# Performance work log

Hardware: AMD Instinct MI355X
Metric: run time of the kernel (lower is better)

The kernel has to match this reference:

```python
"""Hybrid autoregressive decoder trunk: DEPTH post-norm (DeepNorm) layers.
Each layer, with alpha = (2*DEPTH)^(1/4):
  x <- LN1(alpha*x + 0.5*SwiGLU_1(x))                         (macaron half-step FFN)
  p  = x @ W_in   (one combined projection, columns partitioned among head groups)
  x <- LN2(alpha*x + concat[RWKV7(p_A), MultiScalePool(p_B), NSA(p_C)] @ W_out)
  x <- LN3(alpha*x + 0.5*SwiGLU_2(x))                         (macaron half-step FFN)
All token mixers are causal. Input x: (BATCH, SEQ, D_MODEL) float32.
Output: (BATCH, SEQ, D_MODEL).
"""
import numpy as np
import jax
import jax.numpy as jnp
from jax import lax

D_MODEL = 2048
BATCH = 4
SEQ = 4096
DEPTH = 4

F32 = jnp.float32
HEAD_DIM = 64
D_MIX = D_MODEL
D_RWKV = (3 * D_MIX) // 8
D_POOL = D_MIX // 4
D_NSA = D_MIX - D_RWKV - D_POOL
RW_HEADS = D_RWKV // HEAD_DIM
RW_DECAY_LORA = 64
RW_A_LORA = 64
RW_GATE_LORA = 128
RW_GN_EPS = 64e-5
RW_COLS = 3 * D_RWKV + RW_DECAY_LORA + RW_A_LORA + RW_GATE_LORA
RW_SPLITS = (D_RWKV, 2 * D_RWKV, 3 * D_RWKV, 3 * D_RWKV + RW_DECAY_LORA,
             3 * D_RWKV + RW_DECAY_LORA + RW_A_LORA)
POOL_WINDOWS = (2, 4, 8, 16)
POOL_GROUP = D_POOL // 4
NSA_HEADS = D_NSA // HEAD_DIM
NSA_KV_HEADS = 3
NSA_GQA = NSA_HEADS // NSA_KV_HEADS
NSA_KV = NSA_KV_HEADS * HEAD_DIM
NSA_COLS = D_NSA + 6 * NSA_KV + 3 * NSA_HEADS
NSA_SPLITS = (D_NSA, D_NSA + NSA_KV, D_NSA + 2 * NSA_KV, D_NSA + 3 * NSA_KV,
              D_NSA + 4 * NSA_KV, D_NSA + 5 * NSA_KV, D_NSA + 6 * NSA_KV)
CMP_BLOCK = 32
CMP_STRIDE = 16
CMP_HIDDEN = 256
SEL_BLOCK = 64
SEL_TOPK = 16
FORCE_SCORE = 1e9
WINDOW = 512
Q_BLOCK = 128
SEL_Q_CHUNK = 64
ROPE_THETA = 500000.0
ROPE_DIM = HEAD_DIM // 4
D_FF = ((8 * D_MODEL // 3 + 127) // 128) * 128
IN_COLS = RW_COLS + D_POOL + NSA_COLS
ALPHA = (2 * DEPTH) ** 0.25
BETA = (8 * DEPTH) ** -0.25
LN_EPS = 1e-5


def layer_norm(x, g, b):
    xf = x.astype(F32)
    mu = xf.mean(-1, keepdims=True)
    var = jnp.square(xf - mu).mean(-1, keepdims=True)
    return ((xf - mu) * lax.rsqrt(var + LN_EPS) * g + b).astype(x.dtype)


def swiglu(x, w_up, w_down):
    a, b = jnp.split(x @ w_up, 2, axis=-1)
    return (jax.nn.silu(a) * b) @ w_down


def token_shift(t):
    return jnp.pad(t[:, :-1], ((0, 0), (1, 0), (0, 0)))


def partial_rope(x, pos):
    half = ROPE_DIM // 2
    inv_freq = ROPE_THETA ** (-jnp.arange(half, dtype=F32) / half)
    ang = pos.astype(F32)[:, None] * inv_freq
    cos, sin = jnp.cos(ang)[:, None, :], jnp.sin(ang)[:, None, :]
    x1, x2, xp = x[..., :half], x[..., half:ROPE_DIM], x[..., ROPE_DIM:]
    rot = jnp.concatenate([x1 * cos - x2 * sin, x2 * cos + x1 * sin], axis=-1)
    return jnp.concatenate([rot.astype(x.dtype), xp], axis=-1)


def masked_softmax(s, mask):
    s = jnp.where(mask, s.astype(F32), -jnp.inf)
    m = jnp.max(s, axis=-1, keepdims=True)
    m = jnp.where(jnp.isfinite(m), m, 0.0)
    e = jnp.where(mask, jnp.exp(s - m), 0.0)
    return e / jnp.maximum(e.sum(-1, keepdims=True), jnp.finfo(F32).tiny)


def rwkv7_mix(p, mu, w0, w2, a0, a2, g2, k_k, k_a, r_k, gn_g, gn_b):
    """RWKV-7 time mixing. p: (B, S, RW_COLS) -> (B, S, D_RWKV)."""
    B, S, _ = p.shape
    dt = p.dtype
    p = p + (token_shift(p) - p) * mu
    r, k, v, wl, al, gl = jnp.split(p, RW_SPLITS, axis=-1)
    w = -jax.nn.softplus(-(w0 + jnp.tanh(wl) @ w2).astype(F32)) - 0.5
    decay = jnp.exp(-jnp.exp(w))
    a = jax.nn.sigmoid((a0 + al @ a2).astype(F32))
    g = jax.nn.sigmoid(gl) @ g2

    def heads(t):
        return t.astype(F32).reshape(B, S, RW_HEADS, HEAD_DIM)

    kk = heads(k * k_k)
    kk = kk / jnp.maximum(jnp.linalg.norm(kk, axis=-1, keepdims=True), 1e-12)
    k_mod = k.astype(F32) * (1.0 + (a - 1.0) * k_a)
    r_h, k_h, v_h, w_h, a_h = heads(r), heads(k_mod), heads(v), heads(decay), heads(a)

    def step(state, inp):
        r_t, w_t, k_t, v_t, kk_t, a_t = inp
        sa = jnp.einsum('bhvk,bhk->bhv', state, kk_t)
        state = (state * w_t[:, :, None, :]
                 - sa[..., None] * (kk_t * a_t)[:, :, None, :]
                 + v_t[..., :, None] * k_t[..., None, :])
        return state, jnp.einsum('bhvk,bhk->bhv', state, r_t)

    xs = tuple(jnp.moveaxis(t, 1, 0) for t in (r_h, w_h, k_h, v_h, kk, a_h))
    state0 = jnp.zeros((B, RW_HEADS, HEAD_DIM, HEAD_DIM), F32)
    _, y = lax.scan(step, state0, xs)
    y = jnp.moveaxis(y, 0, 1)
    ym = y.mean(-1, keepdims=True)
    yv = jnp.square(y - ym).mean(-1, keepdims=True)
    y = ((y - ym) * lax.rsqrt(yv + RW_GN_EPS)).reshape(B, S, D_RWKV) * gn_g + gn_b
    bonus = (jnp.sum(r_h * k_h * r_k, axis=-1, keepdims=True) * v_h).reshape(B, S, D_RWKV)
    return ((y + bonus) * g).astype(dt)


def pool_mix(p, pool_w, pool_b, pool_scale):
    """Causal multi-scale pooling. p: (B, S, D_POOL) -> (B, S, D_POOL)."""
    B, S, _ = p.shape
    n_g = len(POOL_WINDOWS)
    pf = p.astype(F32).reshape(B, S, n_g, POOL_GROUP)
    cs = jnp.cumsum(pf, axis=1)
    t1 = jnp.arange(1, S + 1, dtype=F32)
    pooled = []
    for gi, win in enumerate(POOL_WINDOWS):
        c = cs[:, :, gi]
        lagged = jnp.pad(c, ((0, 0), (win, 0), (0, 0)))[:, :S]
        count = jnp.minimum(t1, float(win))[None, :, None]
        pooled.append((c - lagged) / count - pf[:, :, gi])
    z = jnp.stack(pooled, axis=2)
    z = jnp.einsum('bsgc,gcd->bsgd', z, pool_w) + pool_b.reshape(n_g, POOL_GROUP)
    z = z * pool_scale.reshape(n_g, POOL_GROUP)
    return z.reshape(B, S, D_POOL).astype(p.dtype)


def compress(blocks, pe, w1, w2):
    h = jnp.einsum('bnlhd,ldf->bnhf', blocks + pe[:, None, :], w1)
    return jax.nn.gelu(h) @ w2


def nsa_mix(p, pos, cmp_pe_k, cmp_pe_v, cmp_k_w1, cmp_k_w2, cmp_v_w1, cmp_v_w2, gate_b):
    """Native sparse attention. p: (B, S, NSA_COLS) -> (B, S, D_NSA)."""
    B, S, _ = p.shape
    dt = p.dtype
    q, kc, vc, ks, vs, kw, vw, gl = jnp.split(p, NSA_SPLITS, axis=-1)
    kv_shape = (B, S, NSA_KV_HEADS, HEAD_DIM)
    q = partial_rope(q.reshape(B, S, NSA_HEADS, HEAD_DIM), pos)
    q = q.reshape(B, S, NSA_KV_HEADS, NSA_GQA, HEAD_DIM) * (HEAD_DIM ** -0.5)
    kc, vc, vs, vw = (t.reshape(kv_shape) for t in (kc, vc, vs, vw))
    ks = partial_rope(ks.reshape(kv_shape), pos)
    kw = partial_rope(kw.reshape(kv_shape), pos)
    gates = jax.nn.sigmoid((gl + gate_b).astype(F32)).reshape(B, S, NSA_KV_HEADS, NSA_GQA, 3)

    n_cmp = (S - CMP_BLOCK) // CMP_STRIDE + 1
    cmp_start = np.arange(n_cmp) * CMP_STRIDE
    cmp_idx = cmp_start[:, None] + np.arange(CMP_BLOCK)[None, :]
    cmp_end = cmp_start + CMP_BLOCK - 1
    k_cmp = compress(kc[:, cmp_idx], cmp_pe_k, cmp_k_w1, cmp_k_w2)
    v_cmp = compress(vc[:, cmp_idx], cmp_pe_v, cmp_v_w1, cmp_v_w2)
    k_cmp = partial_rope(k_cmp, jnp.asarray(cmp_end))
    s_cmp = jnp.einsum('bshgd,bnhd->bshgn', q, k_cmp)
    mask_cmp = (jnp.asarray(cmp_end)[None, :] <= pos[:, None])[None, :, None, None, :]
    p_cmp = masked_softmax(s_cmp, mask_cmp)
    o_cmp = jnp.einsum('bshgn,bnhd->bshgd', p_cmp.astype(dt), v_cmp)

    n_sel = S // SEL_BLOCK
    k_sel = min(SEL_TOPK, n_sel)
    sel_start = np.arange(n_sel) * SEL_BLOCK
    overlap = np.clip(np.minimum(cmp_start[:, None] + CMP_BLOCK, sel_start[None, :] + SEL_BLOCK)
                      - np.maximum(cmp_start[:, None], sel_start[None, :]), 0, None) / CMP_BLOCK
    imp = jnp.einsum('bshgn,nj->bshj', p_cmp, jnp.asarray(overlap, F32))
    blk = jnp.arange(n_sel)[None, :]
    cur = (pos // SEL_BLOCK)[:, None]
    forced = (blk == 0) | (blk == cur) | (blk == cur - 1)
    score = jnp.where(forced[None, :, None, :], FORCE_SCORE, imp)
    score = jnp.where((blk <= cur)[None, :, None, :], score, -jnp.inf)
    top_val, top_idx = lax.top_k(score, k_sel)
    top_ok = top_val > -jnp.inf
    ks_blk = ks.reshape(B, n_sel, SEL_BLOCK, NSA_KV_HEADS, HEAD_DIM).transpose(0, 3, 1, 2, 4)
    vs_blk = vs.reshape(B, n_sel, SEL_BLOCK, NSA_KV_HEADS, HEAD_DIM).transpose(0, 3, 1, 2, 4)
    nc = S // SEL_Q_CHUNK
    b_ix = jnp.arange(B)[:, None, None, None]
    h_ix = jnp.arange(NSA_KV_HEADS)[None, None, :, None]
    tok = jnp.arange(SEL_BLOCK)

    def chunk_first(t):
        return jnp.moveaxis(t.reshape(B, nc, SEL_Q_CHUNK, *t.shape[2:]), 1, 0)

    def sel_chunk(args):
        qc, idx, ok, qpos = args
        kg = ks_blk[b_ix, h_ix, idx]
        vg = vs_blk[b_ix, h_ix, idx]
        kpos = idx[..., None] * SEL_BLOCK + tok
        mask = ok[..., None] & (kpos <= qpos[None, :, None, None, None])
        s = jnp.einsum('bchgd,bchkld->bchgkl', qc, kg)
        pr = masked_softmax(s.reshape(*s.shape[:4], -1), mask.reshape(*mask.shape[:3], 1, -1))
        return jnp.einsum('bchgn,bchnd->bchgd', pr.astype(dt),
                          vg.reshape(*vg.shape[:3], -1, HEAD_DIM))

    o_sel = lax.map(sel_chunk, (chunk_first(q), chunk_first(top_idx), chunk_first(top_ok),
                                pos.reshape(nc, SEL_Q_CHUNK)))
    o_sel = jnp.moveaxis(o_sel, 0, 1).reshape(B, S, NSA_KV_HEADS, NSA_GQA, HEAD_DIM)

    n_qb = S // Q_BLOCK
    span = WINDOW + Q_BLOCK
    win_idx = np.arange(n_qb)[:, None] * Q_BLOCK + np.arange(span)[None, :]
    pad = ((0, 0), (WINDOW, 0), (0, 0), (0, 0))
    kb = jnp.pad(kw, pad)[:, win_idx]
    vb = jnp.pad(vw, pad)[:, win_idx]
    kpos = (win_idx - WINDOW)[:, None, :]
    qpos = np.arange(S).reshape(n_qb, Q_BLOCK)[:, :, None]
    mask_w = (kpos >= 0) & (kpos <= qpos) & (kpos > qpos - WINDOW)
    qb = q.reshape(B, n_qb, Q_BLOCK, NSA_KV_HEADS, NSA_GQA, HEAD_DIM)
    s_w = jnp.einsum('bnqhgd,bnkhd->bnhgqk', qb, kb)
    p_w = masked_softmax(s_w, jnp.asarray(mask_w)[None, :, None, None])
    o_win = jnp.einsum('bnhgqk,bnkhd->bnqhgd', p_w.astype(dt), vb)
    o_win = o_win.reshape(B, S, NSA_KV_HEADS, NSA_GQA, HEAD_DIM)

    o = gates[..., 0:1] * o_cmp + gates[..., 1:2] * o_sel + gates[..., 2:3] * o_win
    return o.reshape(B, S, D_NSA).astype(dt)


def setup_inputs(seed: int = 0) -> dict:
    key = jax.random.key(seed)
    keys = iter(jax.random.split(key, 48))
    L = DEPTH

    def nrm(shape, scale):
        return scale * jax.random.normal(next(keys), shape, F32)

    def unif(shape, lo, hi):
        return jax.random.uniform(next(keys), shape, F32, lo, hi)

    return {
        "x": nrm((BATCH, SEQ, D_MODEL), 1.0),
        "ffn1_w_up": nrm((L, D_MODEL, 2 * D_FF), D_MODEL ** -0.5),
        "ffn1_w_down": nrm((L, D_FF, D_MODEL), BETA * D_FF ** -0.5),
        "ln1_g": 1.0 + nrm((L, D_MODEL), 0.02),
        "ln1_b": nrm((L, D_MODEL), 0.02),
        "w_in": nrm((L, D_MODEL, IN_COLS), D_MODEL ** -0.5),
        "rw_mu": unif((L, RW_COLS), 0.0, 1.0),
        "rw_w0": unif((L, D_RWKV), -6.0, -1.0),
        "rw_w2": nrm((L, RW_DECAY_LORA, D_RWKV), RW_DECAY_LORA ** -0.5),
        "rw_a0": nrm((L, D_RWKV), 0.1),
        "rw_a2": nrm((L, RW_A_LORA, D_RWKV), RW_A_LORA ** -0.5),
        "rw_g2": nrm((L, RW_GATE_LORA, D_RWKV), RW_GATE_LORA ** -0.5),
        "rw_k_k": 0.85 + nrm((L, D_RWKV), 0.02),
        "rw_k_a": 1.0 + nrm((L, D_RWKV), 0.02),
        "rw_r_k": nrm((L, RW_HEADS, HEAD_DIM), 0.1),
        "rw_gn_g": 1.0 + nrm((L, D_RWKV), 0.02),
        "rw_gn_b": nrm((L, D_RWKV), 0.02),
        "pool_w": nrm((L, len(POOL_WINDOWS), POOL_GROUP, POOL_GROUP), POOL_GROUP ** -0.5),
        "pool_b": nrm((L, D_POOL), 0.02),
        "pool_scale": 1.0 + nrm((L, D_POOL), 0.1),
        "nsa_cmp_pe_k": nrm((L, CMP_BLOCK, HEAD_DIM), 0.02),
        "nsa_cmp_pe_v": nrm((L, CMP_BLOCK, HEAD_DIM), 0.02),
        "nsa_cmp_k_w1": nrm((L, CMP_BLOCK, HEAD_DIM, CMP_HIDDEN), (CMP_BLOCK * HEAD_DIM) ** -0.5),
        "nsa_cmp_k_w2": nrm((L, CMP_HIDDEN, HEAD_DIM), CMP_HIDDEN ** -0.5),
        "nsa_cmp_v_w1": nrm((L, CMP_BLOCK, HEAD_DIM, CMP_HIDDEN), (CMP_BLOCK * HEAD_DIM) ** -0.5),
        "nsa_cmp_v_w2": nrm((L, CMP_HIDDEN, HEAD_DIM), CMP_HIDDEN ** -0.5),
        "nsa_gate_b": nrm((L, 3 * NSA_HEADS), 0.1),
        "w_out": nrm((L, D_MIX, D_MODEL), BETA * D_MIX ** -0.5),
        "ln2_g": 1.0 + nrm((L, D_MODEL), 0.02),
        "ln2_b": nrm((L, D_MODEL), 0.02),
        "ffn2_w_up": nrm((L, D_MODEL, 2 * D_FF), D_MODEL ** -0.5),
        "ffn2_w_down": nrm((L, D_FF, D_MODEL), BETA * D_FF ** -0.5),
        "ln3_g": 1.0 + nrm((L, D_MODEL), 0.02),
        "ln3_b": nrm((L, D_MODEL), 0.02),
    }


def reference(x, ffn1_w_up, ffn1_w_down, ln1_g, ln1_b, w_in, rw_mu, rw_w0, rw_w2, rw_a0,
              rw_a2, rw_g2, rw_k_k, rw_k_a, rw_r_k, rw_gn_g, rw_gn_b, pool_w, pool_b,
              pool_scale, nsa_cmp_pe_k, nsa_cmp_pe_v, nsa_cmp_k_w1, nsa_cmp_k_w2,
              nsa_cmp_v_w1, nsa_cmp_v_w2, nsa_gate_b, w_out, ln2_g, ln2_b, ffn2_w_up,
              ffn2_w_down, ln3_g, ln3_b):
    pos = jnp.arange(x.shape[1])
    for l in range(DEPTH):
        x = layer_norm(ALPHA * x + 0.5 * swiglu(x, ffn1_w_up[l], ffn1_w_down[l]), ln1_g[l], ln1_b[l])
        p = x @ w_in[l]
        p_rw, p_pool, p_nsa = jnp.split(p, (RW_COLS, RW_COLS + D_POOL), axis=-1)
        y_rw = rwkv7_mix(p_rw, rw_mu[l], rw_w0[l], rw_w2[l], rw_a0[l], rw_a2[l], rw_g2[l],
                         rw_k_k[l], rw_k_a[l], rw_r_k[l], rw_gn_g[l], rw_gn_b[l])
        y_pool = pool_mix(p_pool, pool_w[l], pool_b[l], pool_scale[l])
        y_nsa = nsa_mix(p_nsa, pos, nsa_cmp_pe_k[l], nsa_cmp_pe_v[l], nsa_cmp_k_w1[l],
                        nsa_cmp_k_w2[l], nsa_cmp_v_w1[l], nsa_cmp_v_w2[l], nsa_gate_b[l])
        y = jnp.concatenate([y_rw, y_pool, y_nsa], axis=-1) @ w_out[l]
        x = layer_norm(ALPHA * x + y, ln2_g[l], ln2_b[l])
        x = layer_norm(ALPHA * x + 0.5 * swiglu(x, ffn2_w_up[l], ffn2_w_down[l]), ln3_g[l], ln3_b[l])
    return x
```

## Files before the change

### kernel.hip

```cpp
#include <hip/hip_runtime.h>
#include <cstdio>
#include <cstdint>
namespace pg8 {
#define PG8_LAS __attribute__((address_space(3)))
typedef unsigned short bf16_t;
typedef short bf16x8 __attribute__((ext_vector_type(8)));
typedef float f32x4 __attribute__((ext_vector_type(4)));
typedef unsigned u32x4 __attribute__((ext_vector_type(4)));
constexpr int BM = 256, BK = 64, HALF = 128, HTB = HALF * BK * 2  , STAGE_BYTES = 8 * HTB, NXCD = 8, WGM = 8;

__host__ __device__ __forceinline__ int lds_byte(int r, int c) { const int st = (r >> 4) * 2 + (c >> 5), rr = r & 15, cc = c & 31, ob = rr * 64 + cc * 2; return st * 1024 + (ob ^ (((ob >> 9) & 1) << 5)); }
__host__ __device__ __forceinline__ void stage_rc(int b, int& R, int& C) { const int st = b / 1024, sb = b % 1024, swz = sb ^ (((sb >> 9) & 1) << 5); R = (st >> 1) * 16 + swz / 64; C = (st & 1) * 32 + (swz % 64) / 2; }
__host__ __device__ __forceinline__ int perm32(int rho) { const int n = rho >> 4, i = rho & 15; return 8 * (i >> 2) + 4 * n + (i & 3); }

struct Unit { int pm, pn; };
struct Gemm { const bf16_t* A; const bf16_t* Bt; int M, N, K; };

struct StaticOrder {
    int nM, nN, nwg, G, c;
    __host__ __device__ void init(int M, int N, int G_, int c_) { nM = M / BM; nN = N / BM; nwg = nM * nN; G = G_; c = c_; }
    __host__ __device__ bool next(int i, Unit& u) const {
        const long L = (long)i * G + c; if (L >= nwg) return false;
        int wgid = (int)L; { const int q = nwg / NXCD, r = nwg % NXCD, xcd = wgid % NXCD, off = wgid / NXCD; wgid = (xcd < r ? xcd * (q + 1) : r * (q + 1) + (xcd - r) * q) + off; }
        const int nig = WGM * nN, gid = wgid / nig, fm = gid * WGM, gsz = (nM - fm) < WGM ? (nM - fm) : WGM;
        u.pm = fm + ((wgid % nig) % gsz); u.pn = (wgid % nig) / gsz; return true;
    }
    __device__ __forceinline__ void a_ready(const Unit&) const {}
    __device__ __forceinline__ void done(const Unit&) const {}
};

__device__ __forceinline__ unsigned cvt_pk_bf16(float lo, float hi) { unsigned r; asm volatile("v_cvt_pk_bf16_f32 %0, %1, %2" : "=v"(r) : "v"(lo), "v"(hi)); return r; }
typedef float f32x2 __attribute__((ext_vector_type(2)));
constexpr int A_MT = 16384, A_DM = 2048, A_GWBW = 12 * A_MT * 2, A_GWN = 27136, A_LNGB = A_GWBW + 4 * 2 * A_GWN;
#define PG8_GAS __attribute__((address_space(1)))
template <class T> __device__ __forceinline__ PG8_GAS T* uni_ptr(T* p) { const unsigned long long v = (unsigned long long)p; const unsigned lo = __builtin_amdgcn_readfirstlane((unsigned)v), hi = __builtin_amdgcn_readfirstlane((unsigned)(v >> 32)); return (PG8_GAS T*)(((unsigned long long)hi << 32) | lo); }
__device__ __forceinline__ f32x2 ln_stats(const float* aux, int q, int row) { const f32x2 s = *(const f32x2*)(aux + ((size_t)q * A_MT + row) * 2); const float mean = s.x * (1.0f / A_DM);
    const float var = s.y * (1.0f / A_DM) - mean * mean; return (f32x2){mean, 1.0f / sqrtf(var + 1e-5f)}; }
struct EpiSwiGLU {
    static constexpr bool PERM = true, AFTER_DRAIN = false;
    bf16_t* H; int ldh; const float* aux; int q, gwo;
    __device__ __forceinline__ void operator()(const f32x4 (&acc)[2][2][4][2], const Unit& u, int wr, int wc, int fr, int fq, PG8_LAS unsigned char* xl) const {
        const int row0 = u.pm * BM + wr * 64 + fr, col0 = u.pn * HALF + wc * 32 + 8 * fq;
        const float* gwa = aux + A_GWBW + gwo + col0; const float* stp = aux + ((size_t)(q < 0 ? 0 : q) * A_MT + row0) * 2;
        f32x4 ga[2], gb[2], ba[2], bb[2]; f32x2 sr[8];
#pragma unroll
        for (int n = 0; n < 2; ++n) { ga[n] = (f32x4){0.f, 0.f, 0.f, 0.f}; gb[n] = ga[n]; ba[n] = ga[n]; bb[n] = ga[n]; }
#pragma unroll
        for (int k = 0; k < 8; ++k) sr[k] = (f32x2){0.f, (float)A_DM * (1.0f - 1e-5f)};
        if (q >= 0) {
#pragma unroll
            for (int n = 0; n < 2; ++n) { ga[n] = *(const f32x4*)(gwa + 4 * n); gb[n] = *(const f32x4*)(gwa + 5504 + 4 * n); ba[n] = *(const f32x4*)(gwa + A_GWN + 4 * n); bb[n] = *(const f32x4*)(gwa + A_GWN + 5504 + 4 * n); }
#pragma unroll
            for (int k = 0; k < 8; ++k) sr[k] = *(const f32x2*)(stp + ((k >> 2) * HALF + (k & 3) * 16) * 2);
        }
        asm volatile("" ::: "memory");
#pragma unroll
        for (int ai = 0; ai < 2; ++ai)
#pragma unroll
            for (int m = 0; m < 4; ++m) { const int row = row0 + ai * HALF + m * 16; bf16_t* rowp = H + (size_t)row * ldh + col0;
                const float mean = sr[ai * 4 + m].x * (1.0f / A_DM), rstd = 1.0f / sqrtf(sr[ai * 4 + m].y * (1.0f / A_DM) - mean * mean + 1e-5f);
                float hv[8];
#pragma unroll
                for (int n = 0; n < 2; ++n) {
#pragma unroll
                    for (int i = 0; i < 4; ++i) { const float a = (acc[ai][0][m][n][i] - mean * ga[n][i]) * rstd + ba[n][i], b = (acc[ai][1][m][n][i] - mean * gb[n][i]) * rstd + bb[n][i];
                        const float e = __builtin_amdgcn_exp2f(a * -1.44269504089f); hv[n * 4 + i] = a * __builtin_amdgcn_rcpf(1.0f + e) * b; } }
                u32x4 w; w.x = cvt_pk_bf16(hv[0], hv[1]); w.y = cvt_pk_bf16(hv[2], hv[3]); w.z = cvt_pk_bf16(hv[4], hv[5]); w.w = cvt_pk_bf16(hv[6], hv[7]);
                *(u32x4*)rowp = w; asm volatile("" ::: "memory"); }
    }
};
struct EpiResid {
    static constexpr bool PERM = false, AFTER_DRAIN = false;
    const float* X; float* Y; bf16_t* YB; int ldc; float alpha, s; int qp, qn;
    __device__ __forceinline__ void operator()(const f32x4 (&acc)[2][2][4][2], const Unit& u, int wr, int wc, int fr, int fq, PG8_LAS unsigned char* xl) const {
        const int urow0 = __builtin_amdgcn_readfirstlane(u.pm * BM + wr * 64), ucol0 = __builtin_amdgcn_readfirstlane(u.pn * BM + wc * 32); const unsigned lob = (unsigned)(fr * ldc + 4 * fq) * 4u;
        float al_ = alpha, sc_ = s; asm volatile("" : "+s"(al_), "+s"(sc_));
        const PG8_GAS float* Xu = uni_ptr(X); PG8_GAS float* Yu = uni_ptr(Y); PG8_GAS bf16_t* YBu = uni_ptr(YB);
        PG8_GAS float* aux = Yu + (size_t)A_MT * A_DM; const PG8_GAS float* lng = aux + A_LNGB + (size_t)(qp < 0 ? 0 : qp) * 2 * A_DM + ucol0 + 4 * fq; const PG8_GAS float* lnb = lng + A_DM;
        PG8_LAS float* wl = (PG8_LAS float*)(xl + (wr * 4 + wc) * 2048); PG8_LAS float* wacc = wl + 256;
#pragma unroll
        for (int e = 0; e < 2; ++e) { const int k = 2 * fq + e, j = 16 * k + fr; f32x2 st = {0.f, 1.f};
            if (qp >= 0) { const f32x2 sr = *(const PG8_GAS f32x2*)(aux + ((size_t)qp * A_MT + urow0 + (k >> 2) * HALF + (k & 3) * 16 + fr) * 2); const float mean = sr.x * (1.0f / A_DM);
                st.x = mean; st.y = 1.0f / sqrtf(sr.y * (1.0f / A_DM) - mean * mean + 1e-5f); }
            *(PG8_LAS f32x2*)(wl + 2 * j) = st; *(PG8_LAS f32x2*)(wacc + 2 * j) = (f32x2){0.f, 0.f}; }
        asm volatile("s_waitcnt lgkmcnt(0)" ::: "memory");
#pragma unroll
        for (int c = 0; c < 4; ++c) { const int ai = c >> 1, bj = c & 1;
            f32x4 gv[2], bv[2];
#pragma unroll
            for (int n = 0; n < 2; ++n) { gv[n] = (f32x4){1.f, 1.f, 1.f, 1.f}; bv[n] = (f32x4){0.f, 0.f, 0.f, 0.f}; }
            if (qp >= 0) {
#pragma unroll
                for (int n = 0; n < 2; ++n) { gv[n] = *(const PG8_GAS f32x4*)(lng + bj * HALF + n * 16); bv[n] = *(const PG8_GAS f32x4*)(lnb + bj * HALF + n * 16); } }
            f32x4 xv[4][2];
#pragma unroll
            for (int m = 0; m < 4; ++m) { int ur = urow0 + ai * HALF + m * 16; asm volatile("" : "+s"(ur));
#pragma unroll
                for (int n = 0; n < 2; ++n) xv[m][n] = *(const PG8_GAS f32x4*)((const PG8_GAS char*)(Xu + (size_t)ur * ldc + ucol0 + bj * HALF + n * 16) + lob); }
            asm volatile("" ::: "memory");
#pragma unroll
            for (int m = 0; m < 4; ++m) { int ur = urow0 + ai * HALF + m * 16; asm volatile("" : "+s"(ur)); const size_t uoff = (size_t)ur * ldc + ucol0 + bj * HALF;
                const int j = 16 * (ai * 4 + m) + fr; const f32x2 st = *(const PG8_LAS f32x2*)(wl + 2 * j); float p1 = 0.f, p2 = 0.f;
#pragma unroll
                for (int n = 0; n < 2; ++n) {
                    const f32x4 x = (xv[m][n] - st.x) * st.y * gv[n] + bv[n];
                    const f32x4 y = x * al_ + acc[ai][bj][m][n] * sc_;
                    *(PG8_GAS f32x4*)((PG8_GAS char*)(Yu + uoff + n * 16) + lob) = y;
                    typedef unsigned u32x2_ __attribute__((ext_vector_type(2))); u32x2_ wb; wb.x = cvt_pk_bf16(y.x, y.y); wb.y = cvt_pk_bf16(y.z, y.w); *(PG8_GAS u32x2_*)((PG8_GAS char*)(YBu + uoff + n * 16) + (lob >> 1)) = wb;
                    p1 += (y.x + y.y) + (y.z + y.w); p2 += (y.x * y.x + y.y * y.y) + (y.z * y.z + y.w * y.w); }
                __hip_atomic_fetch_add(wacc + 2 * j, p1, __ATOMIC_RELAXED, __HIP_MEMORY_SCOPE_WORKGROUP); __hip_atomic_fetch_add(wacc + 2 * j + 1, p2, __ATOMIC_RELAXED, __HIP_MEMORY_SCOPE_WORKGROUP); }
            asm volatile("" ::: "memory"); }
        asm volatile("s_waitcnt lgkmcnt(0)" ::: "memory");
#pragma unroll
        for (int e = 0; e < 2; ++e) { const int k = 2 * fq + e, j = 16 * k + fr; const f32x2 t = *(const PG8_LAS f32x2*)(wacc + 2 * j);
            PG8_GAS float* sp = aux + ((size_t)qn * A_MT + urow0 + (k >> 2) * HALF + (k & 3) * 16 + fr) * 2;
            __hip_atomic_fetch_add(sp, t.x, __ATOMIC_RELAXED, __HIP_MEMORY_SCOPE_AGENT); __hip_atomic_fetch_add(sp + 1, t.y, __ATOMIC_RELAXED, __HIP_MEMORY_SCOPE_AGENT); }
        asm volatile("s_waitcnt lgkmcnt(0)" ::: "memory");
    }
};
struct EpiF32 {
    static constexpr bool PERM = false, AFTER_DRAIN = false;
    float* C; int ldc; const float* aux; int q, gwo;
    __device__ __forceinline__ void operator()(const f32x4 (&acc)[2][2][4][2], const Unit& u, int wr, int wc, int fr, int fq, PG8_LAS unsigned char* xl) const {
        const int row0 = u.pm * BM + wr * 64 + fr, col0 = u.pn * BM + wc * 32 + 4 * fq;
        const float* gw = aux + A_GWBW + gwo + col0; const float* stp = aux + ((size_t)q * A_MT + row0) * 2;
        f32x4 g4[2][2], b4[2][2]; f32x2 sr[8];
#pragma unroll
        for (int bj = 0; bj < 2; ++bj)
#pragma unroll
            for (int n = 0; n < 2; ++n) { g4[bj][n] = *(const f32x4*)(gw + bj * HALF + n * 16); b4[bj][n] = *(const f32x4*)(gw + A_GWN + bj * HALF + n * 16); }
#pragma unroll
        for (int k = 0; k < 8; ++k) sr[k] = *(const f32x2*)(stp + ((k >> 2) * HALF + (k & 3) * 16) * 2);
        asm volatile("" ::: "memory");
#pragma unroll
        for (int ai = 0; ai < 2; ++ai)
#pragma unroll
            for (int m = 0; m < 4; ++m) { const int row = row0 + ai * HALF + m * 16; float* rowp = C + (size_t)row * ldc + col0;
                const float mean = sr[ai * 4 + m].x * (1.0f / A_DM), rstd = 1.0f / sqrtf(sr[ai * 4 + m].y * (1.0f / A_DM) - mean * mean + 1e-5f);
#pragma unroll
                for (int bj = 0; bj < 2; ++bj)
#pragma unroll
                    for (int n = 0; n < 2; ++n) *(f32x4*)(rowp + bj * HALF + n * 16) = (acc[ai][bj][m][n] - g4[bj][n] * mean) * rstd + b4[bj][n];
                asm volatile("" ::: "memory"); }
    }
};

template <class Epi, class Sched, bool ALIGN_EPI = false, bool SP2 = false>
__device__ __forceinline__ void gemm_phase(PG8_LAS unsigned char* lds, const Gemm g, const Sched& S, const Epi& E) {
    int tid_ = threadIdx.x; asm volatile("" : "+v"(tid_));
    const int tid = tid_, wid = __builtin_amdgcn_readfirstlane(tid >> 6), lane = tid & 63, wr = wid >> 2, wc = wid & 3, fr = lane & 15, fq = lane >> 4;
    const int K = g.K, nt = K / BK;
    unsigned voffA[2], voffB[2];
#pragma unroll
    for (int i = 0; i < 2; ++i) { int R, C; stage_rc(tid * 16 + i * 8192, R, C); const int Rb = Epi::PERM ? ((R & ~31) + perm32(R & 31)) : R;
        voffA[i] = (unsigned)(R * K + C) * 2u; voffB[i] = (unsigned)(Rb * K + C) * 2u; }
    const size_t kstep = (size_t)(BK * 2);
    const size_t hstep = (size_t)HALF * K * 2;
    const size_t tstep = 2 * hstep;
    const unsigned ldsw = (unsigned)wid * 1024u;
    const int aoff = lds_byte(wr * 64 + fr, fq * 8), boff = lds_byte(wc * 32 + fr, fq * 8);
#define PG8_SA(b, h) (((b) * 2 + (h)) * HTB)
#define PG8_SB(b, h) ((4 + (b) * 2 + (h)) * HTB)
#define PG8_STAGE(bufoff, gbase, voff) do { _Pragma("unroll") for (int _i = 0; _i < 2; ++_i) \
        __builtin_amdgcn_global_load_lds((const unsigned*)((const char*)(gbase) + (voff)[_i]), (PG8_LAS unsigned*)(lds + (bufoff) + ldsw + _i * 8192), 16, 0, 0); } while (0)
#define PG8_LDA(dst, b, h) do { _Pragma("unroll") for (int m = 0; m < 4; ++m) _Pragma("unroll") for (int k = 0; k < 2; ++k) dst[m][k] = *(const PG8_LAS bf16x8*)(lds + PG8_SA(b, h) + aoff + m * 2048 + k * 1024); } while (0)
#define PG8_LDB(dst, b, h) do { _Pragma("unroll") for (int n = 0; n < 2; ++n) _Pragma("unroll") for (int k = 0; k < 2; ++k) dst[n][k] = *(const PG8_LAS bf16x8*)(lds + PG8_SB(b, h) + boff + n * 2048 + k * 1024); } while (0)
#define PG8_MMA(ai, bj, At, Bt) do { __builtin_amdgcn_s_setprio(1); _Pragma("unroll") for (int m = 0; m < 4; ++m) _Pragma("unroll") for (int n = 0; n < 2; ++n) _Pragma("unroll") for (int k = 0; k < 2; ++k) \
        acc[ai][bj][m][n] = __builtin_amdgcn_mfma_f32_16x16x32_bf16(Bt[n][k], At[m][k], acc[ai][bj][m][n], 0, 0, 0); __builtin_amdgcn_s_setprio(0); } while (0)
#define PG8_WAIT_V(n) asm volatile("s_waitcnt vmcnt(" #n ")" ::: "memory")
#define PG8_WAIT_L(n) asm volatile("s_waitcnt lgkmcnt(" #n ")" ::: "memory")
#define PG8_BAR __builtin_amdgcn_s_barrier()
#define PG8_SCHED __builtin_amdgcn_sched_barrier(0)
    Unit cur, nxt; int ui = 0;
    if (!S.next(0, cur)) return;
    f32x4 acc[2][2][4][2];
#pragma unroll
    for (int a = 0; a < 2; ++a)
#pragma unroll
        for (int b = 0; b < 2; ++b)
#pragma unroll
            for (int m = 0; m < 4; ++m)
#pragma unroll
                for (int n = 0; n < 2; ++n) acc[a][b][m][n] = (f32x4){0.f, 0.f, 0.f, 0.f};
    bf16x8 At[4][2], B0[2][2], B1[2][2];
    const char* cA = (const char*)g.A + (size_t)cur.pm * tstep; const char* cB = (const char*)g.Bt + (size_t)cur.pn * tstep;
    S.a_ready(cur);
    if constexpr (SP2) {
        PG8_STAGE(PG8_SB(0, 0), cB, voffB); PG8_STAGE(PG8_SB(0, 1), cB + hstep, voffB); PG8_STAGE(PG8_SA(0, 0), cA, voffA); PG8_STAGE(PG8_SA(0, 1), cA + hstep, voffA);
        if (wr == 1) PG8_BAR;
        PG8_WAIT_V(2); PG8_BAR;
        PG8_STAGE(PG8_SB(1, 0), cB + kstep, voffB); PG8_STAGE(PG8_SA(1, 0), cA + kstep, voffA); PG8_STAGE(PG8_SB(1, 1), cB + hstep + kstep, voffB);
        PG8_WAIT_V(6); PG8_BAR;
    } else {
        PG8_STAGE(PG8_SB(0, 0), cB, voffB); PG8_STAGE(PG8_SA(0, 0), cA, voffA); PG8_STAGE(PG8_SB(0, 1), cB + hstep, voffB); PG8_STAGE(PG8_SA(0, 1), cA + hstep, voffA);
        if (wr == 1) PG8_BAR;
        PG8_WAIT_V(4); PG8_BAR;
        PG8_STAGE(PG8_SB(1, 0), cB + kstep, voffB); PG8_STAGE(PG8_SA(1, 0), cA + kstep, voffA); PG8_STAGE(PG8_SB(1, 1), cB + hstep + kstep, voffB);
        PG8_WAIT_V(6); PG8_BAR;
    }
    for (;;) {
        const bool has_next = S.next(ui + 1, nxt);
        const char* nA = has_next ? (const char*)g.A + (size_t)nxt.pm * tstep : cA; const char* nB = has_next ? (const char*)g.Bt + (size_t)nxt.pn * tstep : cB;
        for (int t = 0; t < nt; t += 2) {
            const bool last = (t == nt - 2);
            const char* a1 = cA + (size_t)(t + 1) * kstep;
            const char* a2 = last ? nA : cA + (size_t)(t + 2) * kstep; const char* b2 = last ? nB : cB + (size_t)(t + 2) * kstep;
            const char* a3 = a2 + kstep; const char* b3 = b2 + kstep;
            if (last && has_next) S.a_ready(nxt);
            if constexpr (SP2) {
            PG8_LDB(B0, 0, 0); PG8_LDB(B1, 0, 1); PG8_SCHED; PG8_LDA(At, 0, 0); PG8_STAGE(PG8_SA(1, 1), a1 + hstep, voffA);
            PG8_WAIT_V(8); PG8_WAIT_L(0); PG8_BAR; PG8_MMA(0, 0, At, B0); PG8_MMA(0, 1, At, B1); PG8_BAR; PG8_SCHED;
            PG8_LDA(At, 0, 1); PG8_STAGE(PG8_SB(0, 0), b2, voffB); PG8_STAGE(PG8_SB(0, 1), b2 + hstep, voffB); PG8_STAGE(PG8_SA(0, 0), a2, voffA);
            PG8_WAIT_V(8); PG8_WAIT_L(0); PG8_BAR; PG8_MMA(1, 0, At, B0); PG8_MMA(1, 1, At, B1); PG8_BAR; PG8_SCHED;
            PG8_LDB(B0, 1, 0); PG8_LDB(B1, 1, 1); PG8_SCHED; PG8_LDA(At, 1, 0); PG8_STAGE(PG8_SA(0, 1), a2 + hstep, voffA);
            PG8_WAIT_V(8); PG8_WAIT_L(0); PG8_BAR; PG8_MMA(0, 0, At, B0); PG8_MMA(0, 1, At, B1); PG8_BAR; PG8_SCHED;
            PG8_LDA(At, 1, 1); PG8_STAGE(PG8_SB(1, 0), b3, voffB); PG8_STAGE(PG8_SB(1, 1), b3 + hstep, voffB); PG8_STAGE(PG8_SA(1, 0), a3, voffA);
            PG8_WAIT_V(8); PG8_WAIT_L(0); PG8_BAR; PG8_MMA(1, 0, At, B0); PG8_MMA(1, 1, At, B1); PG8_BAR; PG8_SCHED;
            } else {
            PG8_LDB(B0, 0, 0); PG8_SCHED; PG8_LDA(At, 0, 0); PG8_STAGE(PG8_SA(1, 1), a1 + hstep, voffA);
            PG8_WAIT_L(8); PG8_BAR; PG8_WAIT_L(0); PG8_MMA(0, 0, At, B0); PG8_BAR; PG8_SCHED;
            PG8_LDB(B1, 0, 1); PG8_STAGE(PG8_SB(0, 0), b2, voffB);
            PG8_BAR; PG8_WAIT_L(0); PG8_MMA(0, 1, At, B1); PG8_BAR;
            PG8_LDA(At, 0, 1); PG8_STAGE(PG8_SA(0, 0), a2, voffA);
            PG8_BAR; PG8_WAIT_L(0); PG8_MMA(1, 0, At, B0); PG8_BAR; PG8_SCHED;
            PG8_STAGE(PG8_SB(0, 1), b2 + hstep, voffB);
            PG8_WAIT_V(6); PG8_BAR; PG8_MMA(1, 1, At, B1); PG8_BAR;
            PG8_LDB(B0, 1, 0); PG8_SCHED; PG8_LDA(At, 1, 0); PG8_STAGE(PG8_SA(0, 1), a2 + hstep, voffA);
            PG8_WAIT_L(8); PG8_BAR; PG8_WAIT_L(0); PG8_MMA(0, 0, At, B0); PG8_BAR; PG8_SCHED;
            PG8_LDB(B1, 1, 1); PG8_STAGE(PG8_SB(1, 0), b3, voffB);
            PG8_BAR; PG8_WAIT_L(0); PG8_MMA(0, 1, At, B1); PG8_BAR;
            PG8_LDA(At, 1, 1); PG8_STAGE(PG8_SA(1, 0), a3, voffA);
            PG8_BAR; PG8_WAIT_L(0); PG8_MMA(1, 0, At, B0); PG8_BAR; PG8_SCHED;
            PG8_STAGE(PG8_SB(1, 1), b3 + hstep, voffB);
            PG8_WAIT_V(6); PG8_BAR; PG8_MMA(1, 1, At, B1); PG8_BAR;
            }
        }
        if constexpr (ALIGN_EPI) { if (wr == 0) PG8_BAR; }
        if constexpr (!Epi::AFTER_DRAIN) { E(acc, cur, wr, wc, fr, fq, lds + STAGE_BYTES); S.done(cur); }
        if (!has_next) break;
#pragma unroll
        for (int a = 0; a < 2; ++a)
#pragma unroll
            for (int b = 0; b < 2; ++b)
#pragma unroll
                for (int m = 0; m < 4; ++m)
#pragma unroll
                    for (int n = 0; n < 2; ++n) acc[a][b][m][n] = (f32x4){0.f, 0.f, 0.f, 0.f};
        cur = nxt; cA = nA; cB = nB; ++ui;
        if constexpr (ALIGN_EPI) { if (wr == 1) PG8_BAR; }
    }
    PG8_WAIT_V(0);
    if constexpr (!ALIGN_EPI) { if (wr == 0) PG8_BAR; }
    PG8_BAR;
    if constexpr (Epi::AFTER_DRAIN) { E.fused(acc, cur, wr, wc, fr, fq, lds, wid, lane); S.done(cur); }
#undef PG8_SA
#undef PG8_SB
#undef PG8_STAGE
#undef PG8_LDA
#undef PG8_LDB
#undef PG8_MMA
#undef PG8_WAIT_V
#undef PG8_WAIT_L
#undef PG8_BAR
#undef PG8_SCHED
}
}

constexpr int NWAVES = 8, NTHR = 512;
constexpr int NB = 4, SEQ = 4096, DM = 2048, MTOK = NB * SEQ, NLAYER = 4;
constexpr int DFF = 5504, NUP = 2 * DFF;
constexpr int INC = 5028, INP = 5120;
constexpr int DRW = 768, RWC = 2560, PO_POOL = 2560, DPOOL = 512, PO_NSA = 3072;
constexpr int PO_Q = PO_NSA, PO_KC = PO_NSA + 768, PO_VC = PO_KC + 192, PO_KS = PO_VC + 192, PO_VS = PO_KS + 192, PO_KW = PO_VS + 192, PO_VW = PO_KW + 192, PO_GL = PO_VW + 192;
static_assert(PO_GL + 36 == INC, "W_in column map");
constexpr int NCMP = 255, NCMPP = 256;
constexpr float ALPHA = 1.6817928305074290f;
constexpr float LN_EPS = 1e-5f, GN_EPS = 64e-5f;
constexpr int NPH = 1 + 14 * NLAYER;

constexpr size_t MiB = 1u << 20;
constexpr size_t WS_CTL = 0, CTL_ZERO_BYTES = 1 * MiB;
constexpr size_t WS_ROPE = 1 * MiB;
constexpr size_t WS_KC = 2 * MiB, WS_VC = 2 * MiB + 512 * 1024;
constexpr size_t WS_SC = 3 * MiB;
constexpr size_t WS_WUP1 = 8 * MiB, WS_WDN1 = 51 * MiB, WS_WIN = WS_WDN1 + 21 * MiB + 512 * 1024, WS_WOUT = WS_WIN + 20 * MiB, WS_WUP2 = WS_WOUT + 8 * MiB, WS_WDN2 = WS_WUP2 + 43 * MiB;
constexpr size_t WS_XB = 165 * MiB;
static_assert(WS_WDN2 + (size_t)DM * DFF * 2 <= WS_XB, "weights map");
constexpr size_t WS_CAT = 229 * MiB;
constexpr size_t WS_QR = 293 * MiB;
constexpr size_t WS_KS = 317 * MiB, WS_KW = 323 * MiB, WS_VS = 329 * MiB, WS_VW = 335 * MiB;
constexpr size_t WS_P = 341 * MiB;
constexpr size_t WS_H = 661 * MiB;
constexpr size_t WS_Y = 833 * MiB;
constexpr size_t WS_SV = WS_H;
constexpr size_t SV_STRIDE = 48 * MiB;
static_assert(WS_SV + 6 * SV_STRIDE <= WS_Y + 128 * MiB, "scan overlay");
constexpr size_t WS_G = 961 * MiB, WS_YS = 1009 * MiB;
constexpr size_t WS_VST = 1057 * MiB, WS_VWT = 1063 * MiB;
constexpr size_t WS_VCT = 6 * MiB;
constexpr size_t WS_SW = 1069 * MiB;
constexpr size_t WS_W2T = WS_SW, WS_A2T = WS_W2T + 768 * 64 * 2, WS_G2T = WS_A2T + 768 * 64 * 2, WS_PWT = WS_G2T + 768 * 128 * 2;
constexpr size_t WS_W1T = WS_PWT + 4 * 128 * 128 * 2, WS_W2CT = WS_W1T + 2 * 256 * 2048 * 2, WS_CBIAS = WS_W2CT + 2 * 64 * 256 * 2;
constexpr size_t WS_SPREC = 1073 * MiB;
constexpr size_t SPREC_BYTES = 15360, WS_YR = WS_SPREC + (size_t)NB * 12 * 256 * SPREC_BYTES + MiB;
constexpr int GWN = NUP + INP + NUP;
constexpr size_t WS_AUX = WS_YR + 128 * MiB;
constexpr size_t AUX_ST = 0, AUX_GWBW = AUX_ST + (size_t)12 * MTOK * 2 * 4, AUX_ZERO_BYTES = AUX_GWBW + (size_t)NLAYER * 2 * GWN * 4, AUX_LNGB = (AUX_ZERO_BYTES + 255) & ~(size_t)255;
constexpr size_t WS_END = WS_AUX + AUX_LNGB + (size_t)12 * 2 * DM * 4 + MiB;
static_assert(WS_CBIAS + 2 * 256 * 4 <= WS_END, "small weights map");

constexpr int LDS_SCRATCH = 147456;
constexpr int LDS_BYTES = LDS_SCRATCH + 1024, MISC_OFF = LDS_SCRATCH + 320;

#define GAS __attribute__((address_space(1)))
#define LAS __attribute__((address_space(3)))
typedef unsigned short bf16;
typedef float f32x4 __attribute__((ext_vector_type(4)));
typedef float f32x2 __attribute__((ext_vector_type(2)));
typedef unsigned u32x4 __attribute__((ext_vector_type(4)));
typedef unsigned u32x2 __attribute__((ext_vector_type(2)));
#define LDS_WAIT() asm volatile("s_waitcnt lgkmcnt(0)" ::: "memory")
__device__ __forceinline__ unsigned f2bf(float f) { unsigned u = __builtin_bit_cast(unsigned, f); return (u + 0x7fffu + ((u >> 16) & 1u)) >> 16; }
__device__ __forceinline__ unsigned pk2(float lo, float hi) { return f2bf(lo) | (f2bf(hi) << 16); }
__device__ __forceinline__ float bf2f(unsigned short b) { return __builtin_bit_cast(float, ((unsigned)b) << 16); }
__device__ __forceinline__ float wave_sum(float v) {
#pragma unroll
    for (int o = 1; o < 64; o <<= 1) v += __shfl_xor(v, o);
    return v;
}
__device__ __forceinline__ float wave_max(float v) {
#pragma unroll
    for (int o = 1; o < 64; o <<= 1) v = fmaxf(v, __shfl_xor(v, o));
    return v;
}
__device__ __forceinline__ float sigmoidf_(float x) { return 1.0f / (1.0f + expf(-x)); }
template <int CTRL> __device__ __forceinline__ float dpp_f(float v) { return __builtin_bit_cast(float, __builtin_amdgcn_update_dpp(0, __builtin_bit_cast(int, v), CTRL, 0xF, 0xF, true)); }
__device__ __forceinline__ float row16_sum(float v) {
    v += dpp_f<0xB1>(v); v += dpp_f<0x4E>(v); v += dpp_f<0x141>(v); v += dpp_f<0x140>(v); return v;
}

#define XB_TMO      128
#define XB_XCNT(j)  (256  + 64 * (j))
#define XB_XSUB(j)  (1280 + 64 * (j))
#define XB_XGEN(j)  (2304 + 64 * (j))
#define XB_TOP      3328
#define XB_TOPGEN   3392
#define XCD_BAR_WORDS 3456
#define XB_SPIN_CAP (1u << 18)

__device__ __forceinline__ unsigned xb_ld(unsigned* p)              { return __hip_atomic_load(p, __ATOMIC_RELAXED, __HIP_MEMORY_SCOPE_AGENT); }
__device__ __forceinline__ unsigned xb_add(unsigned* p, unsigned v) { return __hip_atomic_fetch_add(p, v, __ATOMIC_RELAXED, __HIP_MEMORY_SCOPE_AGENT); }
__device__ __forceinline__ unsigned xb_xcc_id() { return (unsigned)__builtin_amdgcn_s_getreg((3 << 11) | 20) & 0xFu; }
#define XB_SPIN(cond, bar) do { unsigned _sp = 0; while (cond) { __builtin_amdgcn_s_sleep(1); \
    if ((++_sp & 255u) == 0u) { if (xb_ld(&(bar)[XB_TMO])) break; if (_sp > XB_SPIN_CAP) { atomicAdd(&(bar)[XB_TMO], 1u); break; } } } } while (0)

struct XcdBarrier {
    unsigned* bar; unsigned x;
    volatile LAS unsigned* st;
};

__device__ __forceinline__ XcdBarrier xcd_barrier_post(unsigned* bar, volatile LAS unsigned* st) {
    XcdBarrier b; b.bar = bar; b.x = xb_xcc_id(); b.st = st;
    if (threadIdx.x == 0) (void)xb_add(&bar[XB_XCNT(b.x)], 1u);
    return b;
}
__device__ __forceinline__ void xcd_barrier_complete(unsigned* bar, unsigned x, unsigned& nloc, unsigned& nx) {
    const unsigned G = gridDim.x * gridDim.y * gridDim.z;
    unsigned sum, cnt, mine, sp = 0u;
    for (;;) {
        sum = 0u; cnt = 0u; mine = 0u;
#pragma unroll
        for (unsigned j = 0; j < 16; ++j) { const unsigned c = xb_ld(&bar[XB_XCNT(j)]); sum += c; cnt += (c > 0u) ? 1u : 0u; mine = (j == x) ? c : mine; }
        if (sum == G) break;
        __builtin_amdgcn_s_sleep(1);
        if ((++sp & 255u) == 0u) { if (xb_ld(&bar[XB_TMO])) break; if (sp > XB_SPIN_CAP) { atomicAdd(&bar[XB_TMO], 1u); break; } }
    }
    nloc = mine > 0u ? mine : 1u; nx = cnt > 0u ? cnt : 1u;
}

__device__ __forceinline__ void xcd_barrier(const XcdBarrier& b) {
    asm volatile("s_waitcnt vmcnt(0)" ::: "memory");
    __syncthreads();
    if (threadIdx.x == 0) {
        unsigned* bar = b.bar;
        __builtin_amdgcn_s_waitcnt(0);
        unsigned nloc = b.st[0], nx = b.st[1];
        if (nloc == 0u) { xcd_barrier_complete(bar, b.x, nloc, nx); b.st[0] = nloc; b.st[1] = nx; }
        const unsigned old = xb_add(&bar[XB_XSUB(b.x)], 1u);
        const unsigned gen = old / nloc;
        if (old + 1u == (gen + 1u) * nloc) {
            __builtin_amdgcn_fence(__ATOMIC_RELEASE, "agent");
            asm volatile("s_waitcnt vmcnt(0)" ::: "memory");
            const unsigned og = xb_add(&bar[XB_TOP], 1u);
            const unsigned tg = og / nx;
            if (og + 1u == (tg + 1u) * nx) xb_add(&bar[XB_TOPGEN], 1u);
            else XB_SPIN(xb_ld(&bar[XB_TOPGEN]) == tg, bar);
            __builtin_amdgcn_fence(__ATOMIC_ACQUIRE, "agent");
            xb_add(&bar[XB_XGEN(b.x)], 1u);
            asm volatile("s_waitcnt vmcnt(0)" ::: "memory");
        } else {
            XB_SPIN(xb_ld(&bar[XB_XGEN(b.x)]) == gen, bar);
            __builtin_amdgcn_fence(__ATOMIC_ACQUIRE, "agent");
            asm volatile("s_waitcnt vmcnt(0)" ::: "memory");
        }
    }
    __syncthreads();
}

struct Args { const float* in[34]; float* out; unsigned char* ws; int ph_lo, ph_hi; };
__device__ __forceinline__ int opaque0() { int z = 0; asm volatile("" : "+s"(z)); return z; }
#define OPQ_S(x) asm volatile("" : "+s"(x))
#define OPQ_SI(x) do { (x) = __builtin_amdgcn_readfirstlane(x); asm volatile("" : "+s"(x)); } while (0)
#define OPQ_V(x) asm volatile("" : "+v"(x))
#define INPTR(a, idx) ((a).in[(idx) + opaque0()])
enum { I_X = 0, I_UP1, I_DN1, I_LN1G, I_LN1B, I_WIN, I_MU, I_W0, I_W2, I_A0, I_A2, I_G2, I_KK, I_KA, I_RK, I_GNG, I_GNB, I_PW, I_PB, I_PS, I_PEK, I_PEV, I_CK1, I_CK2, I_CV1, I_CV2, I_GB, I_WOUT, I_LN2G, I_LN2B, I_UP2, I_DN2, I_LN3G, I_LN3B };

template <bool LN = false> __device__ __forceinline__ void transpose_item(const float* W, int K, int Nsrc, bf16* WT, int dst0, LAS float* scr, int k0, int n0, int lane, const float* lng = nullptr, const float* lnb = nullptr, float* gwp = nullptr) {
    const int c4 = lane & 15, rq = lane >> 4; const int n = n0 + 4 * c4; const bool ok = n < Nsrc;
    const float* wp = W + (size_t)(k0 + rq) * Nsrc + n;
    f32x4 sg = {0.f, 0.f, 0.f, 0.f}, sb = sg;
#pragma unroll 8
    for (int i = 0; i < 16; ++i) { f32x4 v = ok ? *(const f32x4*)(wp + (size_t)(4 * i) * Nsrc) : (f32x4){0.f, 0.f, 0.f, 0.f};
        if constexpr (LN) { const float g = lng[k0 + 4 * i + rq], b = lnb[k0 + 4 * i + rq]; sb += v * b; v = v * g; sg += v; }
        LAS float* d = scr + (4 * i + rq) * 65 + 4 * c4; d[0] = v.x; d[1] = v.y; d[2] = v.z; d[3] = v.w; }
    if constexpr (LN) {
#pragma unroll
        for (int e = 0; e < 4; ++e) { sg[e] += __shfl_xor(sg[e], 16); sg[e] += __shfl_xor(sg[e], 32); sb[e] += __shfl_xor(sb[e], 16); sb[e] += __shfl_xor(sb[e], 32); }
        if (rq == 0 && ok) {
#pragma unroll
            for (int e = 0; e < 4; ++e) { __hip_atomic_fetch_add((GAS float*)gwp + n + e, sg[e], __ATOMIC_RELAXED, __HIP_MEMORY_SCOPE_AGENT); __hip_atomic_fetch_add((GAS float*)gwp + GWN + n + e, sb[e], __ATOMIC_RELAXED, __HIP_MEMORY_SCOPE_AGENT); } } }
    LDS_WAIT();
    const int c = lane & 7;
#pragma unroll
    for (int j = 0; j < 8; ++j) { const int nn = (lane >> 3) + 8 * j; const LAS float* s = scr + (8 * c) * 65 + nn;
        u32x4 o; o.x = pk2(s[0 * 65], s[1 * 65]); o.y = pk2(s[2 * 65], s[3 * 65]); o.z = pk2(s[4 * 65], s[5 * 65]); o.w = pk2(s[6 * 65], s[7 * 65]);
        *(u32x4*)(WT + (size_t)(dst0 + nn) * K + k0 + 8 * c) = o; }
    LDS_WAIT();
}
__device__ __forceinline__ int up_dst_row(int n0) { return n0 < DFF ? 256 * (n0 / 128) + (n0 % 128) : 256 * ((n0 - DFF) / 128) + 128 + ((n0 - DFF) % 128); }

__device__ __forceinline__ void phase_wconv(const Args& a, int l, LAS unsigned char* lds, int gw, int NGW, int wave, int lane) {
    OPQ_SI(gw); OPQ_SI(wave); OPQ_V(lane);
    LAS float* scr = (LAS float*)(lds + wave * 16640);
    unsigned char* ws = a.ws + opaque0();
    float* gwl = (float*)(ws + WS_AUX + AUX_GWBW) + (size_t)l * 2 * GWN;
    {
        const int gt = gw * 64 + lane; if (gt < 3 * 2 * (DM / 4)) { const int j = gt / (2 * (DM / 4)), r2 = gt - j * 2 * (DM / 4), isb = r2 / (DM / 4), c4_ = r2 - isb * (DM / 4);
            const float* src = (j == 0 ? (isb ? INPTR(a, I_LN1B) : INPTR(a, I_LN1G)) : j == 1 ? (isb ? INPTR(a, I_LN2B) : INPTR(a, I_LN2G)) : (isb ? INPTR(a, I_LN3B) : INPTR(a, I_LN3G))) + (size_t)l * DM;
            ((f32x4*)(ws + WS_AUX + AUX_LNGB))[((size_t)(3 * l + j) * 2 + isb) * (DM / 4) + c4_] = ((const f32x4*)src)[c4_]; } }
    constexpr int I_UP = (DM / 64) * (NUP / 64), I_DN = (DFF / 64) * (DM / 64), I_IN = (DM / 64) * (INP / 64), I_OUT = (DM / 64) * (DM / 64);
    constexpr int NIT = 2 * I_UP + 2 * I_DN + I_IN + I_OUT + 12 + 12 + 24 + 16 + 256 + 8;
    for (int it = gw; it < NIT; it += NGW) {
        int r = it;
        if (r < 2 * I_UP) { const int which = r / I_UP; r -= which * I_UP; const int nblk = NUP / 64, kb = r / nblk, nb = r % nblk;
            const float* W = a.in[which ? I_UP2 : I_UP1] + (size_t)l * DM * NUP; bf16* WT = (bf16*)(ws + (which ? WS_WUP2 : WS_WUP1));
            const float* lg = which ? INPTR(a, I_LN2G) + (size_t)l * DM : (l > 0 ? INPTR(a, I_LN3G) + (size_t)(l - 1) * DM : nullptr);
            const float* lb = which ? INPTR(a, I_LN2B) + (size_t)l * DM : (l > 0 ? INPTR(a, I_LN3B) + (size_t)(l - 1) * DM : nullptr);
            if (lg) transpose_item<true>(W, DM, NUP, WT, up_dst_row(64 * nb), scr, 64 * kb, 64 * nb, lane, lg, lb, gwl + (which ? NUP + INP : 0)); else transpose_item<false>(W, DM, NUP, WT, up_dst_row(64 * nb), scr, 64 * kb, 64 * nb, lane); continue; }
        r -= 2 * I_UP;
        if (r < 2 * I_DN) { const int which = r / I_DN; r -= which * I_DN; const int nblk = DM / 64, kb = r / nblk, nb = r % nblk;
            const float* W = a.in[which ? I_DN2 : I_DN1] + (size_t)l * DFF * DM; bf16* WT = (bf16*)(ws + (which ? WS_WDN2 : WS_WDN1));
            transpose_item(W, DFF, DM, WT, 64 * nb, scr, 64 * kb, 64 * nb, lane); continue; }
        r -= 2 * I_DN;
        if (r < I_IN) { const int nblk = INP / 64, kb = r / nblk, nb = r % nblk;
            transpose_item<true>(INPTR(a, I_WIN) + (size_t)l * DM * INC, DM, INC, (bf16*)(ws + WS_WIN), 64 * nb, scr, 64 * kb, 64 * nb, lane, INPTR(a, I_LN1G) + (size_t)l * DM, INPTR(a, I_LN1B) + (size_t)l * DM, gwl + NUP); continue; }
        r -= I_IN;
        if (r < I_OUT) { const int nblk = DM / 64, kb = r / nblk, nb = r % nblk;
            transpose_item(INPTR(a, I_WOUT) + (size_t)l * DM * DM, DM, DM, (bf16*)(ws + WS_WOUT), 64 * nb, scr, 64 * kb, 64 * nb, lane); continue; }
        r -= I_OUT;
        if (r < 12) { transpose_item(INPTR(a, I_W2) + (size_t)l * 64 * DRW, 64, DRW, (bf16*)(ws + WS_W2T), 64 * r, scr, 0, 64 * r, lane); continue; } r -= 12;
        if (r < 12) { transpose_item(INPTR(a, I_A2) + (size_t)l * 64 * DRW, 64, DRW, (bf16*)(ws + WS_A2T), 64 * r, scr, 0, 64 * r, lane); continue; } r -= 12;
        if (r < 24) { const int kb = r / 12, nb = r % 12; transpose_item(INPTR(a, I_G2) + (size_t)l * 128 * DRW, 128, DRW, (bf16*)(ws + WS_G2T), 64 * nb, scr, 64 * kb, 64 * nb, lane); continue; } r -= 24;
        if (r < 16) { const int gi = r >> 2, q = r & 3, kb = q >> 1, nb = q & 1; transpose_item(INPTR(a, I_PW) + ((size_t)l * 4 + gi) * 128 * 128, 128, 128, (bf16*)(ws + WS_PWT) + gi * 128 * 128, 64 * nb, scr, 64 * kb, 64 * nb, lane); continue; } r -= 16;
        if (r < 256) { const int ten = r >> 7, q = r & 127, kb = q >> 2, nb = q & 3; transpose_item(INPTR(a, ten ? I_CV1 : I_CK1) + (size_t)l * 2048 * 256, 2048, 256, (bf16*)(ws + WS_W1T) + (size_t)ten * 256 * 2048, 64 * nb, scr, 64 * kb, 64 * nb, lane); continue; } r -= 256;
        { const int ten = r >> 2, kb = r & 3; transpose_item(INPTR(a, ten ? I_CV2 : I_CK2) + (size_t)l * 256 * 64, 256, 64, (bf16*)(ws + WS_W2CT) + (size_t)ten * 64 * 256, 0, scr, 64 * kb, 0, lane); }
    }
}

__device__ __forceinline__ void phase_prologue(const Args& a, int gtid, int NGT) {
    OPQ_V(gtid);
    const f32x4* x4 = (const f32x4*)INPTR(a, I_X); u32x2* xb = (u32x2*)(a.ws + WS_XB);
    for (size_t i = gtid; i < (size_t)MTOK * DM / 4; i += NGT) { const f32x4 v = x4[i]; u32x2 o; o.x = pk2(v.x, v.y); o.y = pk2(v.z, v.w); xb[i] = o; }
    f32x2* rope = (f32x2*)(a.ws + WS_ROPE);
    for (int i = gtid; i < SEQ * 8; i += NGT) { const int s = i >> 3, k = i & 7;
        const float inv = powf(500000.0f, -(float)k * 0.125f); const float ang = (float)s * inv;
        const double ad = (double)ang; const double q = __builtin_rint(ad * 0.15915494309189535); const double rr = ad - q * 6.283185307179586;
        const float rf = (float)rr; rope[i] = (f32x2){cosf(rf), sinf(rf)}; }
}

__device__ __forceinline__ void phase_ln(const float* Y, const float* g, const float* b, float* X, bf16* XB, float* stats, int gw, int NGW, int lane) {
    OPQ_SI(gw); OPQ_V(lane);
    f32x4 gv[8], bv[8];
#pragma unroll
    for (int j = 0; j < 8; ++j) { gv[j] = ((const f32x4*)g)[64 * j + lane]; bv[j] = ((const f32x4*)b)[64 * j + lane]; }
    if (gw < NWAVES) { f32x4* gd = (f32x4*)(stats + 2 * MTOK) + gw * 64 + lane; gd[0] = ((const f32x4*)g)[gw * 64 + lane]; gd[512] = ((const f32x4*)b)[gw * 64 + lane]; }
    f32x4 nx[8];
    { const f32x4* yr0 = (const f32x4*)(Y + (size_t)(gw < MTOK ? gw : 0) * DM) + lane;
#pragma unroll
        for (int j = 0; j < 8; ++j) nx[j] = yr0[64 * j]; }
    for (int m = gw; m < MTOK; m += NGW) {
        f32x4 v[8]; float s = 0.f;
#pragma unroll
        for (int j = 0; j < 8; ++j) v[j] = nx[j];
        { const int mn = m + NGW < MTOK ? m + NGW : m; const f32x4* yrn = (const f32x4*)(Y + (size_t)mn * DM) + lane;
#pragma unroll
            for (int j = 0; j < 8; ++j) nx[j] = yrn[64 * j]; }
#pragma unroll
        for (int j = 0; j < 8; ++j) s += (v[j].x + v[j].y) + (v[j].z + v[j].w);
        const float mean = wave_sum(s) * (1.f / DM); float s2 = 0.f;
#pragma unroll
        for (int j = 0; j < 8; ++j) { v[j] = v[j] - mean; s2 += (v[j].x * v[j].x + v[j].y * v[j].y) + (v[j].z * v[j].z + v[j].w * v[j].w); }
        const float rstd = 1.f / sqrtf(wave_sum(s2) * (1.f / DM) + LN_EPS);
        if (lane == 0) *(f32x2*)(stats + 2 * (size_t)m) = (f32x2){mean, rstd};
        u32x2* xb = (u32x2*)(XB + (size_t)m * DM) + lane;
        if (X) { f32x4* xr = (f32x4*)(X + (size_t)m * DM) + lane;
#pragma unroll
            for (int j = 0; j < 8; ++j) { const f32x4 o = v[j] * rstd * gv[j] + bv[j]; xr[64 * j] = o; } }
#pragma unroll
        for (int j = 0; j < 8; ++j) { const f32x4 o = v[j] * rstd * gv[j] + bv[j]; u32x2 w; w.x = pk2(o.x, o.y); w.y = pk2(o.z, o.w); xb[64 * j] = w; }
    }
}


typedef float f32x16 __attribute__((ext_vector_type(16)));
typedef short bf16x8 __attribute__((ext_vector_type(8)));
#define MFMA32(a, b, c) __builtin_amdgcn_mfma_f32_32x32x16_bf16((a), (b), (c), 0, 0, 0)
#define WSYNC() asm volatile("s_waitcnt lgkmcnt(0)" ::: "memory")
__device__ __forceinline__ void half_swap(float x, float& lo, float& hi) { float a = x, b = x; asm volatile("s_nop 1\n\tv_permlane32_swap_b32 %0, %1" : "+v"(a), "+v"(b)); lo = a; hi = b; }
__device__ __forceinline__ float half_max(float x) { float lo, hi; half_swap(x, lo, hi); return fmaxf(lo, hi); }
__device__ __forceinline__ float half_sum(float x) { float lo, hi; half_swap(x, lo, hi); return lo + hi; }
__device__ __forceinline__ float other_half(float x, int h) { float lo, hi; half_swap(x, lo, hi); return h ? lo : hi; }
__device__ __forceinline__ unsigned cvtpk(float lo, float hi) { unsigned r; asm volatile("v_cvt_pk_bf16_f32 %0, %1, %2" : "=v"(r) : "v"(lo), "v"(hi)); return r; }
__device__ __forceinline__ float half32_sum(float v) { v = row16_sum(v); float a = v, b = v; asm volatile("s_nop 1\n\tv_permlane16_swap_b32 %0, %1" : "+v"(a), "+v"(b)); return a + b; }
__device__ __forceinline__ int vt_pos(int k) { return 16 * ((k >> 2) & 1) + 8 * (k >> 4) + 4 * ((k >> 3) & 1) + (k & 3); }
__device__ __forceinline__ float fexp(float x) { return __builtin_amdgcn_exp2f(x * 1.4426950408889634f); }
__device__ __forceinline__ float fsigmoid(float x) { return __builtin_amdgcn_rcpf(1.0f + __builtin_amdgcn_exp2f(x * -1.4426950408889634f)); }
__device__ __forceinline__ float ftanh(float x) { const float xc = fminf(fmaxf(x, -15.f), 15.f); return 1.0f - 2.0f * __builtin_amdgcn_rcpf(1.0f + __builtin_amdgcn_exp2f(xc * 2.8853900817779268f)); }
__device__ __forceinline__ float fsoftplus(float z) { return z > 20.f ? z : __builtin_amdgcn_logf(1.0f + __builtin_amdgcn_exp2f(z * 1.4426950408889634f)) * 0.6931471805599453f; }

#ifndef REP_MASK
#define REP_MASK 0
#endif
#ifndef M1_PREFETCH
#define M1_PREFETCH 1
#endif
constexpr int XP = 264, ZP = 520, HP = 264;
__device__ __forceinline__ bf16x8 lds_frag(const LAS bf16* p) { return *(const LAS bf16x8*)p; }
__device__ __forceinline__ bf16x8 cvt8(const f32x4 a, const f32x4 b) { u32x4 w; w.x = cvtpk(a.x, a.y); w.y = cvtpk(a.z, a.w); w.z = cvtpk(b.x, b.y); w.w = cvtpk(b.z, b.w); return __builtin_bit_cast(bf16x8, w); }
__device__ __forceinline__ void phase_m1(const Args& a, int l, LAS unsigned char* lds, int bid, int G, int tid, int wave, int lane) {
    OPQ_SI(bid); OPQ_V(tid); OPQ_SI(wave); lane = tid & 63;
    unsigned char* ws = a.ws + opaque0(); const float* P = (const float*)(ws + WS_P);
    const int r = lane & 31, h = lane >> 5;
    const f32x2* rope = (const f32x2*)(ws + WS_ROPE);
    for (int rp1 = 0; rp1 < (((REP_MASK) >> 22) & 1 ? 2 : 1); ++rp1)
    for (int unit = bid; unit < MTOK / 64; unit += G) {
        const int t0 = unit * 64, b = t0 >> 12, s0 = t0 & (SEQ - 1);
        LAS bf16* XL = (LAS bf16*)lds;
        LAS bf16* ZL = (LAS bf16*)(lds + 64 * XP * 2);
        { const float* mu = INPTR(a, I_MU) + (size_t)l * RWC;
#pragma unroll 8
            for (int i = tid; i < 64 * 256; i += NTHR) { const int tt = i >> 8, j = i & 255, col = 2304 + j; const int m = t0 + tt;
                const float pc = P[(size_t)m * INP + col]; const float pp = (s0 + tt) > 0 ? P[(size_t)(m - 1) * INP + col] : 0.f; const float v = pc + (pp - pc) * mu[col];
                const float f = j < 64 ? ftanh(v) : (j < 128 ? v : fsigmoid(v)); XL[tt * XP + j] = (bf16)f2bf(f); }
            {
                const int ch = tid, gi = ch >> 7, win = 2 << gi; const float* pp = P + (size_t)t0 * INP + PO_POOL + ch; float sum = 0.f;
                for (int j = 1; j < win; ++j) if (s0 - j >= 0) sum += pp[-(ptrdiff_t)j * INP];
#pragma unroll 8
                for (int tt = 0; tt < 64; ++tt) { const int s = s0 + tt; const float cur = pp[(size_t)tt * INP]; sum += cur; const int cnt = (s + 1) < win ? (s + 1) : win;
                    ZL[tt * ZP + ch] = (bf16)f2bf(sum / (float)cnt - cur); if (s - win + 1 >= 0) sum -= pp[((ptrdiff_t)tt - win + 1) * INP]; } } }
        __syncthreads();
        {
            const float* mu = INPTR(a, I_MU) + (size_t)l * RWC; const float* w0 = INPTR(a, I_W0) + (size_t)l * DRW; const float* a0 = INPTR(a, I_A0) + (size_t)l * DRW;
            const float* k_k = INPTR(a, I_KK) + (size_t)l * DRW; const float* k_a = INPTR(a, I_KA) + (size_t)l * DRW; const float* r_k = INPTR(a, I_RK) + (size_t)l * DRW;
            const bf16* W2T = (const bf16*)(ws + WS_W2T); const bf16* A2T = (const bf16*)(ws + WS_A2T); const bf16* G2T = (const bf16*)(ws + WS_G2T);
            float* vKK = (float*)(ws + WS_SV); float* vWR = (float*)(ws + WS_SV + SV_STRIDE); float* vW = (float*)(ws + WS_SV + 2 * SV_STRIDE);
            float* vKM = (float*)(ws + WS_SV + 3 * SV_STRIDE); float* vBB = (float*)(ws + WS_SV + 4 * SV_STRIDE); float* vV = (float*)(ws + WS_SV + 5 * SV_STRIDE);
            float* vG = (float*)(ws + WS_G); float* SC = (float*)(ws + WS_SC);
#pragma unroll 1
            for (int jj = 0; jj < 3; ++jj) {
                const int job = wave + 8 * jj, hd = job >> 1, th = job & 1;
                f32x16 aU[2], aA[2];
#pragma unroll
                for (int t = 0; t < 2; ++t)
#pragma unroll
                    for (int i = 0; i < 16; ++i) { aU[t][i] = 0.f; aA[t][i] = 0.f; }
                const LAS bf16* xa = XL + (32 * th + r) * XP + 8 * h;
#pragma unroll
                for (int ks = 0; ks < 4; ++ks) { const bf16x8 xt = lds_frag(xa + 16 * ks), xl = lds_frag(xa + 64 + 16 * ks);
#pragma unroll
                    for (int t = 0; t < 2; ++t) { const int c = hd * 64 + 32 * t + r;
                        aU[t] = MFMA32(xt, *(const bf16x8*)(W2T + (size_t)c * 64 + 16 * ks + 8 * h), aU[t]);
                        aA[t] = MFMA32(xl, *(const bf16x8*)(A2T + (size_t)c * 64 + 16 * ks + 8 * h), aA[t]); } }
                float pmr[2], pmk[2], pmv[2], pw0[2], pa0[2], pkk[2], pka[2], prk[2];
#pragma unroll
                for (int t = 0; t < 2; ++t) { const int c = hd * 64 + 32 * t + r; pmr[t] = mu[c]; pmk[t] = mu[768 + c]; pmv[t] = mu[1536 + c]; pw0[t] = w0[c]; pa0[t] = a0[c]; pkk[t] = k_k[c]; pka[t] = k_a[c]; prk[t] = r_k[c]; }
                const int lo_p = 4 * h * INP + hd * 64 + r, lo_s = 4 * h * DRW + hd * 64 + r;
                float ld[2][12];
#define M1_LOADROW(buf, i) do { int mr_ = t0 + 32 * th + ((i) & 3) + 8 * ((i) >> 2); OPQ_SI(mr_); const bool first_ = (s0 + 32 * th + ((i) & 3) + 8 * ((i) >> 2) + 4 * h) == 0; \
        const float* pc_ = P + (size_t)mr_ * INP; const float* pp_ = pc_ - INP; _Pragma("unroll") for (int t = 0; t < 2; ++t) { const int o = lo_p + 32 * t; \
        buf[6 * t + 0] = pc_[o]; buf[6 * t + 1] = pc_[o + 768]; buf[6 * t + 2] = pc_[o + 1536]; buf[6 * t + 3] = first_ ? 0.f : pp_[o]; buf[6 * t + 4] = first_ ? 0.f : pp_[o + 768]; buf[6 * t + 5] = first_ ? 0.f : pp_[o + 1536]; } } while (0)
                M1_LOADROW(ld[0], 0);
#pragma unroll
                for (int i = 0; i < 16; ++i) {
#if M1_PREFETCH
                    if (i + 1 < 16) M1_LOADROW(ld[(i + 1) & 1], i + 1);
#else
                    if (i > 0) M1_LOADROW(ld[i & 1], i);
#endif
                    int mrow = t0 + 32 * th + (i & 3) + 8 * (i >> 2); OPQ_SI(mrow);
                    float rr[2], kv[2], vv[2], dec[2], av[2], kr[2], km[2];
                    float ss = 0.f, s1 = 0.f, s2 = 0.f, s3 = 0.f;
#pragma unroll
                    for (int t = 0; t < 2; ++t) { const float* L = ld[i & 1] + 6 * t;
                        const float rc = L[0], kc = L[1], vc = L[2], rp = L[3], kp = L[4], vp = L[5];
                        rr[t] = rc + (rp - rc) * pmr[t]; kv[t] = kc + (kp - kc) * pmk[t]; vv[t] = vc + (vp - vc) * pmv[t];
                        const float uu = pw0[t] + aU[t][i]; const float z = -uu; const float sp = fsoftplus(z); dec[t] = fexp(-fexp(-sp - 0.5f));
                        av[t] = fsigmoid(pa0[t] + aA[t][i]);
                        kr[t] = kv[t] * pkk[t]; km[t] = kv[t] * (1.0f + (av[t] - 1.0f) * pka[t]);
                        ss += kr[t] * kr[t]; s1 += kr[t] * av[t] * rr[t]; s2 += km[t] * rr[t]; s3 += rr[t] * km[t] * prk[t]; }
                    ss = half32_sum(ss); s1 = half32_sum(s1); s2 = half32_sum(s2); s3 = half32_sum(s3);
                    const float invn = 1.0f / fmaxf(sqrtf(ss), 1e-12f);
                    const size_t ro = (size_t)mrow * DRW;
#pragma unroll
                    for (int t = 0; t < 2; ++t) { const int o = lo_s + 32 * t; const float kk = kr[t] * invn;
                        (vKK + ro)[o] = kk; (vWR + ro)[o] = dec[t] * rr[t]; (vW + ro)[o] = dec[t]; (vKM + ro)[o] = km[t]; (vBB + ro)[o] = kk * av[t]; (vV + ro)[o] = vv[t]; }
                    if (r == 0) *(f32x4*)(SC + ((size_t)mrow * 12 + hd) * 4 + 4 * h * 48) = (f32x4){s1 * invn, s2, s3, 0.f};
                    asm volatile("" ::: "memory");
                }
#undef M1_LOADROW
                { f32x16 aG[2];
#pragma unroll
                    for (int t = 0; t < 2; ++t)
#pragma unroll
                        for (int i = 0; i < 16; ++i) aG[t][i] = 0.f;
#pragma unroll
                    for (int ks = 0; ks < 8; ++ks) { const bf16x8 xg = lds_frag(xa + 128 + 16 * ks);
#pragma unroll
                        for (int t = 0; t < 2; ++t) { const int c = hd * 64 + 32 * t + r; aG[t] = MFMA32(xg, *(const bf16x8*)(G2T + (size_t)c * 128 + 16 * ks + 8 * h), aG[t]); } }
#pragma unroll
                    for (int i = 0; i < 16; ++i) { int mrow = t0 + 32 * th + (i & 3) + 8 * (i >> 2); OPQ_SI(mrow); float* gp = vG + (size_t)mrow * DRW;
#pragma unroll
                        for (int t = 0; t < 2; ++t) gp[lo_s + 32 * t] = aG[t][i]; } }
            }
        }
        {
            int lane_b = lane; OPQ_V(lane_b); const int r = lane_b & 31, h = lane_b >> 5;
            const int gi = wave >> 1, th = wave & 1; const bf16* PWT = (const bf16*)(ws + WS_PWT) + gi * 128 * 128;
            const float* pb = INPTR(a, I_PB) + (size_t)l * DPOOL + gi * 128; const float* psc = INPTR(a, I_PS) + (size_t)l * DPOOL + gi * 128; bf16* CAT = (bf16*)(ws + WS_CAT);
            f32x16 acc[4];
#pragma unroll
            for (int t = 0; t < 4; ++t)
#pragma unroll
                for (int i = 0; i < 16; ++i) acc[t][i] = 0.f;
            const LAS bf16* za = ZL + (32 * th + r) * ZP + gi * 128 + 8 * h;
#pragma unroll
            for (int ks = 0; ks < 8; ++ks) { const bf16x8 zf = lds_frag(za + 16 * ks);
#pragma unroll
                for (int t = 0; t < 4; ++t) acc[t] = MFMA32(zf, *(const bf16x8*)(PWT + (size_t)(32 * t + r) * 128 + 16 * ks + 8 * h), acc[t]); }
#pragma unroll
            for (int t = 0; t < 4; ++t) { const int d = 32 * t + r; const float bv = pb[d], sv = psc[d];
#pragma unroll
                for (int i = 0; i < 16; ++i) { const int m = t0 + 32 * th + (i & 3) + 8 * (i >> 2) + 4 * h; CAT[(size_t)m * DM + DRW + gi * 128 + d] = (bf16)f2bf((acc[t][i] + bv) * sv); } }
        }
        __syncthreads();
        {
            int tid_c = tid; OPQ_V(tid_c); const int tid = tid_c;
            bf16* QR = (bf16*)(ws + WS_QR); bf16* KS = (bf16*)(ws + WS_KS); bf16* KW = (bf16*)(ws + WS_KW); bf16* VST = (bf16*)(ws + WS_VST); bf16* VWT = (bf16*)(ws + WS_VWT);
            LAS float* T0 = (LAS float*)lds; LAS float* T1 = T0 + 64 * 193;
#pragma unroll 1
            for (int c = tid; c < 1152; c += NTHR) {
                int src; float scale = 1.f; const int d = c & 63; const bool isq = c < 768; const int cc = isq ? c : (c < 960 ? c - 768 : c - 960);
                bf16* dbase;
                if (isq) { src = PO_Q + c; dbase = QR + (size_t)t0 * 768 + c; scale = 0.125f * 1.4426950408889634f; }
                else if (c < 960) { src = PO_KS + cc; dbase = KS + ((size_t)(b * 3 + (cc >> 6)) * SEQ + s0) * 64 + (cc & 63); }
                else { src = PO_KW + cc; dbase = KW + ((size_t)(b * 3 + (cc >> 6)) * SEQ + s0) * 64 + (cc & 63); }
                const int dstep = isq ? 768 : 64; const bool rot = d < 16; const int po = d < 8 ? 8 : -8; const float sg = d < 8 ? -1.f : 1.f;
                const float* pr = P + (size_t)t0 * INP + src; const f32x2* rp = rope + s0 * 8 + (d & 7);
#pragma unroll 1
                for (int t8 = 0; t8 < 64; t8 += 8) { float v[8], pv[8]; f32x2 cs[8];
#pragma unroll
                    for (int e = 0; e < 8; ++e) { v[e] = pr[(size_t)(t8 + e) * INP]; pv[e] = pr[(size_t)(t8 + e) * INP + (rot ? po : 0)]; cs[e] = rp[(t8 + e) * 8]; }
#pragma unroll
                    for (int e = 0; e < 8; ++e) { const float o = rot ? v[e] * cs[e].x + sg * pv[e] * cs[e].y : v[e]; dbase[(size_t)(t8 + e) * dstep] = (bf16)f2bf(o * scale); } } }
            if (tid < 384) { const int c = tid; const float* pr = P + (size_t)t0 * INP + (c < 192 ? PO_VS + c : PO_VW + (c - 192)); LAS float* td = c < 192 ? T0 + c : T1 + (c - 192);
#pragma unroll 1
                for (int t8 = 0; t8 < 64; t8 += 16) { float v[16];
#pragma unroll
                    for (int e = 0; e < 16; ++e) v[e] = pr[(size_t)(t8 + e) * INP];
#pragma unroll
                    for (int e = 0; e < 16; ++e) td[(t8 + e) * 193] = v[e]; } }
            __syncthreads();
            for (int i = tid; i < 384 * 64; i += NTHR) { const int c2 = i >> 6, tok = i & 63; const int which = c2 >= 192, c = which ? c2 - 192 : c2;
                const float v = (which ? T1 : T0)[tok * 193 + c]; const int sk = s0 + tok;
                bf16* dst = (which ? VWT : VST) + (((size_t)(b * 3 + (c >> 6)) * 128 + (sk >> 5)) * 64 + (c & 63)) * 32 + vt_pos(sk & 31); *dst = (bf16)f2bf(v); }
        }
        __syncthreads();
    }
    {
        int lane_d = lane; OPQ_V(lane_d); const int r = lane_d & 31, h = lane_d >> 5;
        LAS bf16* HL = (LAS bf16*)lds;
        bf16* KC = (bf16*)(ws + WS_KC); bf16* VCT = (bf16*)(ws + WS_VCT);
        for (int rp2 = 0; rp2 < (((REP_MASK) >> 23) & 1 ? 2 : 1); ++rp2)
        for (int u = bid; u < 2 * NB * 3 * 8; u += G) {
            const int ten = u / 96, q = u - ten * 96, b = q / 24, q2 = q - b * 24, hh = q2 >> 3, nt = q2 & 7, n0 = 32 * nt;
            const bf16* W1T = (const bf16*)(ws + WS_W1T) + (size_t)ten * 256 * 2048 + (size_t)(32 * wave + r) * 2048 + 8 * h;
            const int tk0 = 16 * (n0 + r);
            const float* pa = P + ((size_t)b * SEQ + tk0) * INP + (ten ? PO_VC : PO_KC) + hh * 64 + 8 * h;
            const float* pep = INPTR(a, ten ? I_PEV : I_PEK) + (size_t)l * 2048 + 8 * h;
            f32x16 acc;
#pragma unroll
            for (int i = 0; i < 16; ++i) acc[i] = 0.f;
            f32x4 xa[2][8]; bf16x8 wb[2][4];
#define CMP_LOAD(sl, ll) do { const bool ok_ = tk0 + (ll) < SEQ; const float* pl_ = pa + (size_t)(ll) * INP; const float* pe_ = pep + 64 * (ll); _Pragma("unroll") for (int ds = 0; ds < 4; ++ds) { \
        xa[sl][2 * ds] = (ok_ ? *(const f32x4*)(pl_ + 16 * ds) : (f32x4){0.f, 0.f, 0.f, 0.f}) + *(const f32x4*)(pe_ + 16 * ds); xa[sl][2 * ds + 1] = (ok_ ? *(const f32x4*)(pl_ + 16 * ds + 4) : (f32x4){0.f, 0.f, 0.f, 0.f}) + *(const f32x4*)(pe_ + 16 * ds + 4); \
        wb[sl][ds] = *(const bf16x8*)(W1T + 64 * (ll) + 16 * ds); } } while (0)
            CMP_LOAD(0, 0);
#pragma unroll 1
            for (int ll = 0; ll < 32; ll += 2) {
                CMP_LOAD(1, ll + 1);
#pragma unroll
                for (int ds = 0; ds < 4; ++ds) acc = MFMA32(cvt8(xa[0][2 * ds], xa[0][2 * ds + 1]), wb[0][ds], acc);
                if (ll + 2 < 32) CMP_LOAD(0, ll + 2);
#pragma unroll
                for (int ds = 0; ds < 4; ++ds) acc = MFMA32(cvt8(xa[1][2 * ds], xa[1][2 * ds + 1]), wb[1][ds], acc);
            }
#undef CMP_LOAD
            {
#pragma unroll
                for (int i = 0; i < 16; ++i) { const float x = acc[i]; const float gl = 0.5f * x * (1.0f + ftanh(0.7978845608028654f * (x + 0.044715f * x * x * x)));
                    HL[((i & 3) + 8 * (i >> 2) + 4 * h) * HP + 32 * wave + r] = (bf16)f2bf(gl); } }
            __syncthreads();
            if (wave < 2) {
                const bf16* W2CT = (const bf16*)(ws + WS_W2CT) + (size_t)ten * 64 * 256 + (size_t)(32 * wave + r) * 256 + 8 * h;
                f32x16 o;
#pragma unroll
                for (int i = 0; i < 16; ++i) o[i] = 0.f;
                const LAS bf16* ha = HL + r * HP + 8 * h;
#pragma unroll
                for (int ks = 0; ks < 16; ++ks) o = MFMA32(lds_frag(ha + 16 * ks), *(const bf16x8*)(W2CT + 16 * ks), o);
                const int d = 32 * wave + r;
#pragma unroll
                for (int i = 0; i < 16; ++i) { const int n = n0 + (i & 3) + 8 * (i >> 2) + 4 * h; float v = o[i];
                    if (ten == 0) { const float other = dpp_f<0x128>(v);
                        if (wave == 0 && r < 16) { const f32x2 cs = rope[((16 * n + 31) & (SEQ - 1)) * 8 + (r & 7)]; v = r < 8 ? v * cs.x - other * cs.y : v * cs.x + other * cs.y; }
                        if (n < NCMP) KC[((size_t)(b * 3 + hh) * NCMPP + n) * 64 + d] = (bf16)f2bf(v); }
                    else if (n < NCMP) VCT[(((size_t)(b * 3 + hh) * 8 + (n >> 5)) * 64 + d) * 32 + vt_pos(n & 31)] = (bf16)f2bf(v); }
            }
            __syncthreads();
        }
    }
}

constexpr int SPX = 72;
__device__ __forceinline__ void phase_scan_prep(const Args& a, LAS unsigned char* lds, int gw, int NGW, int wave, int lane) {
    OPQ_SI(gw); OPQ_SI(wave); OPQ_V(lane);
    unsigned char* ws = a.ws + opaque0();
    LAS unsigned char* wl = lds + wave * 16384;
    LAS bf16* XA = (LAS bf16*)wl; LAS bf16* XR = XA + 16 * SPX; LAS bf16* XB_ = XR + 16 * SPX; LAS bf16* XK = XB_ + 16 * SPX;
    LAS float* GB = (LAS float*)(wl + 4 * 16 * SPX * 2); LAS float* GK = GB + 256; LAS float* HB = GK + 256; LAS float* HK = HB + 256; LAS float* NM = HK + 256;
    const int r = lane & 31, h = lane >> 5;
    const GAS float* vKK = (const GAS float*)(ws + WS_SV); const GAS float* vWR = (const GAS float*)(ws + WS_SV + SV_STRIDE); const GAS float* vW = (const GAS float*)(ws + WS_SV + 2 * SV_STRIDE);
    const GAS float* vKM = (const GAS float*)(ws + WS_SV + 3 * SV_STRIDE); const GAS float* vBB = (const GAS float*)(ws + WS_SV + 4 * SV_STRIDE); const GAS float* vV = (const GAS float*)(ws + WS_SV + 5 * SV_STRIDE);
#pragma unroll 1
    for (int item = gw; item < NB * 12 * 256; item += NGW) {
        const int hd = item >> 8, c = item & 255, b = hd / 12, hh = hd - b * 12;
        const size_t o0 = ((size_t)b * SEQ + 16 * c) * DRW + hh * 64 + lane;
        GAS unsigned char* rec = (GAS unsigned char*)(ws + WS_SPREC) + (size_t)item * SPREC_BYTES;
        float al[16], rh[16], be[16], ka[16], vv[16]; float g = 1.f;
#pragma unroll
        for (int t = 0; t < 16; ++t) { const size_t o = o0 + (size_t)t * DRW; const float w = vW[o], kk = vKK[o], bb = vBB[o], km = vKM[o], wr = vWR[o]; vv[t] = vV[o];
            al[t] = g * kk; rh[t] = g * wr; g *= w; const float ig = 1.0f / g; be[t] = bb * ig; ka[t] = km * ig; }
#pragma unroll
        for (int t = 0; t < 16; ++t) { XA[t * SPX + lane] = (bf16)f2bf(al[t]); XR[t * SPX + lane] = (bf16)f2bf(rh[t]); XB_[t * SPX + lane] = (bf16)f2bf(be[t]); XK[t * SPX + lane] = (bf16)f2bf(ka[t]); }
#pragma unroll
        for (int hp = 0; hp < 2; ++hp) {
            u32x4 wb, wk, wv;
            wb.x = cvtpk(be[4 * hp + 0], be[4 * hp + 1]); wb.y = cvtpk(be[4 * hp + 2], be[4 * hp + 3]); wb.z = cvtpk(be[8 + 4 * hp + 0], be[8 + 4 * hp + 1]); wb.w = cvtpk(be[8 + 4 * hp + 2], be[8 + 4 * hp + 3]);
            wk.x = cvtpk(ka[4 * hp + 0], ka[4 * hp + 1]); wk.y = cvtpk(ka[4 * hp + 2], ka[4 * hp + 3]); wk.z = cvtpk(ka[8 + 4 * hp + 0], ka[8 + 4 * hp + 1]); wk.w = cvtpk(ka[8 + 4 * hp + 2], ka[8 + 4 * hp + 3]);
            wv.x = cvtpk(vv[4 * hp + 0], vv[4 * hp + 1]); wv.y = cvtpk(vv[4 * hp + 2], vv[4 * hp + 3]); wv.z = cvtpk(vv[8 + 4 * hp + 0], vv[8 + 4 * hp + 1]); wv.w = cvtpk(vv[8 + 4 * hp + 2], vv[8 + 4 * hp + 3]);
            *(GAS u32x4*)(rec + 4096 + ((h * 2 + hp) * 32 + r) * 16) = wb; *(GAS u32x4*)(rec + 6144 + ((h * 2 + hp) * 32 + r) * 16) = wk;
            *(GAS u32x4*)(rec + 9216 + h * 3072 + 2048 + (hp * 32 + r) * 16) = wv; }
        *(GAS float*)(rec + 8704 + ((h * 2 + ((r >> 2) & 1)) * 16 + (r & 3) + 4 * (r >> 3)) * 4) = g;
        WSYNC();
        const bool lo16 = r < 16; const bf16x8 zf = {0, 0, 0, 0, 0, 0, 0, 0};
#define SP_GRAM(X1, X2, OUT, INCL) do { f32x16 D; _Pragma("unroll") for (int i = 0; i < 16; ++i) D[i] = 0.f; \
            _Pragma("unroll") for (int ks = 0; ks < 4; ++ks) { const bf16x8 fa = lo16 ? *(const LAS bf16x8*)(X1 + r * SPX + 16 * ks + 8 * h) : zf, fb = lo16 ? *(const LAS bf16x8*)(X2 + r * SPX + 16 * ks + 8 * h) : zf; D = MFMA32(fa, fb, D); } \
            if (lo16) { _Pragma("unroll") for (int i = 0; i < 8; ++i) { const int t = (i & 3) + 8 * (i >> 2) + 4 * h; OUT[t * 16 + r] = (INCL ? r <= t : r < t) ? D[i] : 0.f; } } } while (0)
        SP_GRAM(XA, XB_, GB, false); SP_GRAM(XA, XK, GK, false); SP_GRAM(XR, XB_, HB, true); SP_GRAM(XR, XK, HK, true);
#undef SP_GRAM
        WSYNC();
        { const int cc = lane & 15; float n[16];
#pragma unroll
            for (int t = 0; t < 16; ++t) { float acc = t == cc ? 1.f : 0.f;
#pragma unroll
                for (int s2 = 0; s2 < t; ++s2) acc -= GB[t * 16 + s2] * n[s2];
                n[t] = acc; }
            if (lane < 16) {
#pragma unroll
                for (int t = 0; t < 16; ++t) NM[t * 16 + cc] = n[t]; } }
        if (lo16) { u32x4 w_; const LAS float* hr = HB + r * 16 + 4 * h;
            w_.x = cvtpk(hr[0], hr[1]); w_.y = cvtpk(hr[2], hr[3]); w_.z = cvtpk(hr[8], hr[9]); w_.w = cvtpk(hr[10], hr[11]); *(GAS u32x4*)(rec + 8192 + (h * 16 + r) * 16) = w_; }
        WSYNC();
        { float ap[16];
#pragma unroll
            for (int t = 0; t < 16; ++t) { float acc = 0.f;
#pragma unroll
                for (int s2 = 0; s2 <= t; ++s2) acc = fmaf(NM[t * 16 + s2], al[s2], acc);
                ap[t] = acc; }
#pragma unroll
            for (int t = 0; t < 16; ++t) XA[t * SPX + lane] = (bf16)f2bf(ap[t]); }
        WSYNC();
        if (lo16) {
#pragma unroll
            for (int ks = 0; ks < 4; ++ks) { const LAS bf16* pa = XA + r * SPX + 16 * ks + 4 * h; const LAS bf16* pr = XR + r * SPX + 16 * ks + 4 * h;
                const u32x2 a0 = *(const LAS u32x2*)pa, a1 = *(const LAS u32x2*)(pa + 8), r0 = *(const LAS u32x2*)pr, r1 = *(const LAS u32x2*)(pr + 8);
                *(GAS u32x4*)(rec + ((ks * 2 + h) * 16 + r) * 16) = (u32x4){a0.x, a0.y, a1.x, a1.y}; *(GAS u32x4*)(rec + 2048 + ((ks * 2 + h) * 16 + r) * 16) = (u32x4){r0.x, r0.y, r1.x, r1.y}; } }
        { float wq[16], p1[16], yk[16];
#pragma unroll
            for (int t = 0; t < 16; ++t) { float acc = 0.f, acy = 0.f;
#pragma unroll
                for (int s2 = 0; s2 <= t; ++s2) { if (s2 < t) acc = fmaf(GK[t * 16 + s2], vv[s2], acc); acy = fmaf(HK[t * 16 + s2], vv[s2], acy); }
                wq[t] = acc; yk[t] = acy; }
#pragma unroll
            for (int t = 0; t < 16; ++t) { float acc = 0.f;
#pragma unroll
                for (int s2 = 0; s2 <= t; ++s2) acc = fmaf(NM[t * 16 + s2], wq[s2], acc);
                p1[t] = acc; }
            GAS unsigned char* rv = rec + 9216 + h * 3072;
#pragma unroll
            for (int hq = 0; hq < 2; ++hq) { u32x4 wp, wy;
                wp.x = cvtpk(p1[4 * hq + 0], p1[4 * hq + 1]); wp.y = cvtpk(p1[4 * hq + 2], p1[4 * hq + 3]); wp.z = cvtpk(p1[8 + 4 * hq + 0], p1[8 + 4 * hq + 1]); wp.w = cvtpk(p1[8 + 4 * hq + 2], p1[8 + 4 * hq + 3]);
                wy.x = cvtpk(yk[4 * hq + 0], yk[4 * hq + 1]); wy.y = cvtpk(yk[4 * hq + 2], yk[4 * hq + 3]); wy.z = cvtpk(yk[8 + 4 * hq + 0], yk[8 + 4 * hq + 1]); wy.w = cvtpk(yk[8 + 4 * hq + 2], yk[8 + 4 * hq + 3]);
                *(GAS u32x4*)(rv + (hq * 32 + r) * 16) = wp; *(GAS u32x4*)(rv + 1024 + (hq * 32 + r) * 16) = wy; } }
        WSYNC();
    }
}
__device__ __forceinline__ void scan_seq(const Args& a, LAS unsigned char* lds, int grp, int lane) {
    OPQ_SI(grp); OPQ_V(lane);
    __builtin_amdgcn_s_setprio(3);
    unsigned char* ws = a.ws + opaque0();
    const int hd = grp % 48, vt = grp / 48, b = hd / 12, hh = hd - b * 12;
    const int r = lane & 31, h = lane >> 5; const bool lo16 = r < 16;
    LAS unsigned char* RS = lds + 16384;
    const GAS unsigned char* recs = (const GAS unsigned char*)(ws + WS_SPREC) + (size_t)hd * 256 * SPREC_BYTES;
    GAS float* yp = (GAS float*)(ws + WS_YS) + (size_t)b * SEQ * DRW + hh * 64 + 32 * vt + r;
    const bf16x8 zf = {0, 0, 0, 0, 0, 0, 0, 0};
    f32x16 T0, T1;
#pragma unroll
    for (int i = 0; i < 16; ++i) { T0[i] = 0.f; T1[i] = 0.f; }
#define SQ_DMA(slot, ck) do { const GAS unsigned char* rp_ = recs + (size_t)(ck) * SPREC_BYTES + lane * 16; LAS unsigned char* ls_ = RS + (slot) * 12288; \
        _Pragma("unroll") for (int q = 0; q < 9; ++q) __builtin_amdgcn_global_load_lds((const unsigned*)(rp_ + 1024 * q), (LAS unsigned*)(ls_ + 1024 * q), 16, 0, 0); \
        _Pragma("unroll") for (int q = 0; q < 3; ++q) __builtin_amdgcn_global_load_lds((const unsigned*)(rp_ + 9216 + 3072 * vt + 1024 * q), (LAS unsigned*)(ls_ + 9216 + 1024 * q), 16, 0, 0); } while (0)
    SQ_DMA(0, 0); SQ_DMA(1, 1);
#pragma unroll 1
    for (int ck = 0; ck < 256; ++ck) {
        const LAS unsigned char* L = RS + (ck & 1) * 12288;
        if (ck == 0) asm volatile("s_waitcnt vmcnt(12)" ::: "memory"); else if (ck + 1 < 256) asm volatile("s_waitcnt vmcnt(20)" ::: "memory"); else asm volatile("s_waitcnt vmcnt(0)" ::: "memory");
        bf16x8 tb[4];
#pragma unroll
        for (int s2 = 0; s2 < 2; ++s2) { u32x4 w0, w1;
            w0.x = cvtpk(T0[8 * s2], T0[8 * s2 + 1]); w0.y = cvtpk(T0[8 * s2 + 2], T0[8 * s2 + 3]); w0.z = cvtpk(T0[8 * s2 + 4], T0[8 * s2 + 5]); w0.w = cvtpk(T0[8 * s2 + 6], T0[8 * s2 + 7]);
            w1.x = cvtpk(T1[8 * s2], T1[8 * s2 + 1]); w1.y = cvtpk(T1[8 * s2 + 2], T1[8 * s2 + 3]); w1.z = cvtpk(T1[8 * s2 + 4], T1[8 * s2 + 5]); w1.w = cvtpk(T1[8 * s2 + 6], T1[8 * s2 + 7]);
            tb[s2] = __builtin_bit_cast(bf16x8, w0); tb[2 + s2] = __builtin_bit_cast(bf16x8, w1); }
        f32x16 aU, aY;
#pragma unroll
        for (int i = 0; i < 16; ++i) { aU[i] = 0.f; aY[i] = 0.f; }
        { const u32x4 yk = *(const LAS u32x4*)(L + 9216 + 1024 + lane * 16);
            aY[0] = __builtin_bit_cast(float, yk.x << 16); aY[1] = __builtin_bit_cast(float, yk.x & 0xffff0000u); aY[2] = __builtin_bit_cast(float, yk.y << 16); aY[3] = __builtin_bit_cast(float, yk.y & 0xffff0000u);
            aY[4] = __builtin_bit_cast(float, yk.z << 16); aY[5] = __builtin_bit_cast(float, yk.z & 0xffff0000u); aY[6] = __builtin_bit_cast(float, yk.w << 16); aY[7] = __builtin_bit_cast(float, yk.w & 0xffff0000u); }
#pragma unroll
        for (int ks = 0; ks < 4; ++ks) { const bf16x8 fa = lo16 ? *(const LAS bf16x8*)(L + ((ks * 2 + h) * 16 + r) * 16) : zf, fr = lo16 ? *(const LAS bf16x8*)(L + 2048 + ((ks * 2 + h) * 16 + r) * 16) : zf;
            aU = MFMA32(fa, tb[ks], aU); aY = MFMA32(fr, tb[ks], aY); }
        bf16x8 ub;
        { const u32x4 p1 = *(const LAS u32x4*)(L + 9216 + lane * 16); float u[8];
            u[0] = -aU[0] - __builtin_bit_cast(float, p1.x << 16); u[1] = -aU[1] - __builtin_bit_cast(float, p1.x & 0xffff0000u); u[2] = -aU[2] - __builtin_bit_cast(float, p1.y << 16); u[3] = -aU[3] - __builtin_bit_cast(float, p1.y & 0xffff0000u);
            u[4] = -aU[4] - __builtin_bit_cast(float, p1.z << 16); u[5] = -aU[5] - __builtin_bit_cast(float, p1.z & 0xffff0000u); u[6] = -aU[6] - __builtin_bit_cast(float, p1.w << 16); u[7] = -aU[7] - __builtin_bit_cast(float, p1.w & 0xffff0000u);
            u32x4 w_; w_.x = cvtpk(u[0], u[1]); w_.y = cvtpk(u[2], u[3]); w_.z = cvtpk(u[4], u[5]); w_.w = cvtpk(u[6], u[7]); ub = __builtin_bit_cast(bf16x8, w_); }
        { const bf16x8 fh = lo16 ? *(const LAS bf16x8*)(L + 8192 + (h * 16 + r) * 16) : zf; aY = MFMA32(fh, ub, aY); }
        { const bf16x8 fv = *(const LAS bf16x8*)(L + 9216 + 2048 + lane * 16);
            const bf16x8 b0 = *(const LAS bf16x8*)(L + 4096 + lane * 16), b1 = *(const LAS bf16x8*)(L + 4096 + 1024 + lane * 16), k0 = *(const LAS bf16x8*)(L + 6144 + lane * 16), k1 = *(const LAS bf16x8*)(L + 6144 + 1024 + lane * 16);
            T0 = MFMA32(b0, ub, T0); T1 = MFMA32(b1, ub, T1); T0 = MFMA32(k0, fv, T0); T1 = MFMA32(k1, fv, T1);
#pragma unroll
            for (int q = 0; q < 4; ++q) { const f32x4 g0 = *(const LAS f32x4*)(L + 8704 + (h * 16 + 4 * q) * 4), g1 = *(const LAS f32x4*)(L + 8704 + ((2 + h) * 16 + 4 * q) * 4);
                T0[4 * q] *= g0.x; T0[4 * q + 1] *= g0.y; T0[4 * q + 2] *= g0.z; T0[4 * q + 3] *= g0.w; T1[4 * q] *= g1.x; T1[4 * q + 1] *= g1.y; T1[4 * q + 2] *= g1.z; T1[4 * q + 3] *= g1.w; } }
#pragma unroll
        for (int i = 0; i < 8; ++i) yp[((size_t)ck * 16 + (i & 3) + 8 * (i >> 2) + 4 * h) * DRW] = aY[i];
        asm volatile("s_waitcnt lgkmcnt(0)" ::: "memory");
        if (ck + 2 < 256) SQ_DMA(ck & 1, ck + 2);
    }
#undef SQ_DMA
    asm volatile("s_waitcnt vmcnt(0)" ::: "memory");
    __builtin_amdgcn_s_setprio(0);
}

template <bool WITH_V> __device__ __forceinline__ void dma_tile(LAS unsigned char* RW, const bf16* Kb, int key0, unsigned koff, const bf16* Vt, unsigned voff) {
    const char* kp = (const char*)(Kb + (size_t)key0 * 64) + koff;
#pragma unroll
    for (int q = 0; q < 4; ++q) __builtin_amdgcn_global_load_lds((const unsigned*)(kp + 1024 * q), (LAS unsigned*)(RW + q * 1024), 16, 0, 0);
    if (WITH_V) { const char* vp = (const char*)(Vt + (size_t)(key0 >> 5) * 2048) + voff;
#pragma unroll
        for (int q = 0; q < 4; ++q) __builtin_amdgcn_global_load_lds((const unsigned*)(vp + 1024 * q), (LAS unsigned*)(RW + (4 + q) * 1024), 16, 0, 0); }
}
template <bool WITH_V> __device__ __forceinline__ void read_tile(const LAS unsigned char* RW, unsigned krd, unsigned vrd, bf16x8 (&kf)[4], bf16x8 (&vf)[2][2], bool younger) {
    if (younger) { if (WITH_V) asm volatile("s_waitcnt vmcnt(8)" ::: "memory"); else asm volatile("s_waitcnt vmcnt(4)" ::: "memory"); } else asm volatile("s_waitcnt vmcnt(0)" ::: "memory");
    const int rk = (krd >> 7) & 7, hh = krd & 1;
#pragma unroll
    for (int ks = 0; ks < 4; ++ks) kf[ks] = *(const LAS bf16x8*)(RW + (krd & ~1u) + (((2 * ks + hh) ^ rk) << 4));
    if (WITH_V) {
#pragma unroll
        for (int q = 0; q < 4; ++q) { const int dt = q >> 1, s = q & 1; const unsigned row = (vrd >> 6) + 32 * dt; vf[dt][s] = *(const LAS bf16x8*)(RW + 4096 + row * 64 + ((((2 * hh + s)) ^ ((row >> 2) & 3)) << 4)); } }
    asm volatile("s_waitcnt lgkmcnt(0)" ::: "memory");
}
__device__ __forceinline__ f32x16 qk_tile(const bf16x8 (&kf)[4], const bf16x8 (&qf)[4]) {
    f32x16 S;
#pragma unroll
    for (int i = 0; i < 16; ++i) S[i] = 0.f;
#pragma unroll
    for (int ks = 0; ks < 4; ++ks) S = MFMA32(kf[ks], qf[ks], S);
    return S;
}
__device__ __forceinline__ void pv_tile(const float (&p)[16], const bf16x8 (&vf)[2][2], f32x16 (&O)[2]) {
#pragma unroll
    for (int s = 0; s < 2; ++s) { u32x4 w; w.x = cvtpk(p[8 * s], p[8 * s + 1]); w.y = cvtpk(p[8 * s + 2], p[8 * s + 3]); w.z = cvtpk(p[8 * s + 4], p[8 * s + 5]); w.w = cvtpk(p[8 * s + 6], p[8 * s + 7]);
        const bf16x8 pf = __builtin_bit_cast(bf16x8, w);
#pragma unroll
        for (int dt = 0; dt < 2; ++dt) O[dt] = MFMA32(vf[dt][s], pf, O[dt]); }
}
__device__ __forceinline__ void att_rest(f32x16& S, const bf16x8 (&vf)[2][2], int key0, int h, bool masked, int klo, int khi, bool colsel, float& m, float& l, f32x16 (&O)[2]) {
    if (masked) { const int kb = key0 + 4 * h;
#pragma unroll
        for (int i = 0; i < 16; ++i) { const int key = kb + (i & 3) + 8 * (i >> 2); S[i] = (key <= khi && key >= klo) ? S[i] : -INFINITY; } }
    float tmax = fmaxf(fmaxf(fmaxf(S[0], S[1]), fmaxf(S[2], S[3])), fmaxf(fmaxf(S[4], S[5]), fmaxf(S[6], S[7])));
    tmax = fmaxf(tmax, fmaxf(fmaxf(fmaxf(S[8], S[9]), fmaxf(S[10], S[11])), fmaxf(fmaxf(S[12], S[13]), fmaxf(S[14], S[15]))));
    tmax = half_max(tmax); tmax = colsel ? tmax : -INFINITY;
    if (__builtin_amdgcn_ballot_w64(tmax > m + 8.0f) != 0ull) {
        const float mn = fmaxf(m, tmax); const float ms = mn == -INFINITY ? 0.f : mn; const float alpha = __builtin_amdgcn_exp2f(m - ms);
        l *= alpha; m = mn;
#pragma unroll
        for (int dt = 0; dt < 2; ++dt)
#pragma unroll
            for (int i = 0; i < 16; ++i) O[dt][i] *= alpha;
    }
    float msx = m == -INFINITY ? 0.f : m; msx = colsel ? msx : INFINITY;
    float p[16]; float ps = 0.f;
#pragma unroll
    for (int i = 0; i < 16; ++i) { p[i] = __builtin_amdgcn_exp2f(S[i] - msx); ps += p[i]; }
    l += half_sum(ps);
    pv_tile(p, vf, O);
}
constexpr int NSA_RING0 = 16384;
static_assert(NSA_RING0 + 8 * 16384 <= LDS_SCRATCH, "attention LDS map");
__device__ __forceinline__ void phase_nsa(const Args& a, int qi, int l, LAS unsigned char* lds, int slot, int lane) {
    OPQ_SI(slot); OPQ_V(lane);
    unsigned char* ws = a.ws + opaque0();
    LAS float* impl = (LAS float*)(lds + slot * 2048);
    LAS unsigned char* RW = lds + NSA_RING0 + slot * 16384;
    const bf16* QR = (const bf16*)(ws + WS_QR); const float* P = (const float*)(ws + WS_P); const float* gate_b = INPTR(a, I_GB) + (size_t)l * 36; bf16* CAT = (bf16*)(ws + WS_CAT);
    unsigned* qctr = (unsigned*)(ws + WS_CTL) + 8192 + 64 * qi;
    const int r = lane & 31, h = lane >> 5, g = r & 3, ql = r >> 2;
    const unsigned koff = (unsigned)((lane >> 3) * 128 + (((lane & 7) ^ ((lane >> 3) & 7)) << 4)), voff = (unsigned)((lane >> 2) * 64 + (((lane & 3) ^ (((lane >> 2) >> 2) & 3)) << 4));
    const unsigned krd = (unsigned)(r * 128) | (unsigned)h, vrd = (unsigned)(r * 64);
    const int myx = (int)(xb_xcc_id() & 7u); int qsel = 0;
    for (;;) {
        int item = 0, qx = 0;
        for (;;) { qx = (myx + qsel) & 7; if (lane == 0) item = (int)atomicAdd(qctr + 8 * qx, 1u); item = __builtin_amdgcn_readfirstlane(item); if (item < 96 * 8 || qsel >= 7) break; ++qsel; }
        if (item >= 96 * 8) break;
        const int up = item >> 3, wave = item & 7, k3 = up / 3, e3 = up - 3 * k3;
        const int bk = e3 < 2 ? qx : 8 + (qx >> 1); const int qt = e3 == 0 ? 63 - 2 * k3 : (e3 == 1 ? 62 - 2 * k3 : 62 - 2 * k3 + (qx & 1));
        const int b = bk / 3, kvh = bk - b * 3;
        const int tile0 = qt * 64, cur = qt; const int qp = tile0 + 8 * wave + ql; const size_t mq = (size_t)b * SEQ + qp; const int head = kvh * 4 + g;
        bf16x8 qf[4];
#pragma unroll
        for (int ks = 0; ks < 4; ++ks) qf[ks] = *(const bf16x8*)(QR + mq * 768 + head * 64 + 16 * ks + 8 * h);
        float g0, g1, g2;
        { const float* gl = P + mq * INP + PO_GL + head * 3; const float* gb = gate_b + head * 3; g0 = sigmoidf_(gl[0] + gb[0]); g1 = sigmoidf_(gl[1] + gb[1]); g2 = sigmoidf_(gl[2] + gb[2]); }
        f32x16 out[2], O[2]; bf16x8 kf[4]; bf16x8 vf[2][2];
#pragma unroll
        for (int dt = 0; dt < 2; ++dt)
#pragma unroll
            for (int i = 0; i < 16; ++i) out[dt][i] = 0.f;
        unsigned long long mymask = (2ull << cur) - 1ull, umask = mymask;
        const int qpw = tile0 + 8 * wave + 7;
        {
            const bf16* Kb = (const bf16*)(ws + WS_KC) + (size_t)(b * 3 + kvh) * NCMPP * 64; const bf16* Vt = (const bf16*)(ws + WS_VCT) + (size_t)(b * 3 + kvh) * 8 * 2048;
            const int nvw = qpw >= 31 ? ((qpw - 31) >> 4) + 1 : 0; const int nvq = qp >= 31 ? ((qp - 31) >> 4) + 1 : 0; const int ntile = (nvw + 31) >> 5;
            const bool need_imp = cur >= 16;
            if (ntile > 0) {
                float m = -INFINITY, ls = 0.f;
                dma_tile<false>(RW, Kb, 0, koff, Vt, voff);
#pragma unroll 1
                for (int kt = 0; kt < ntile; ++kt) { read_tile<false>(RW, krd, vrd, kf, vf, false); if (kt + 1 < ntile) dma_tile<false>(RW, Kb, 32 * (kt + 1), koff, Vt, voff); else dma_tile<true>(RW, Kb, 0, koff, Vt, voff);
                    const f32x16 S = qk_tile(kf, qf);
                    float tmax = -INFINITY; float sv[16];
#pragma unroll
                    for (int i = 0; i < 16; ++i) { const int n = 32 * kt + (i & 3) + 8 * (i >> 2) + 4 * h; sv[i] = n < nvq ? S[i] : -INFINITY; tmax = fmaxf(tmax, sv[i]); }
                    tmax = half_max(tmax); const float mn = fmaxf(m, tmax); const float ms = mn == -INFINITY ? 0.f : mn; float ps = 0.f;
#pragma unroll
                    for (int i = 0; i < 16; ++i) ps += __builtin_amdgcn_exp2f(sv[i] - ms);
                    ls = ls * __builtin_amdgcn_exp2f(m - ms) + half_sum(ps); m = mn; }
                const float ms = m == -INFINITY ? 0.f : m; const float inv = 1.0f / fmaxf(ls, 1.17549435e-38f);
                float carry = 0.f;
#pragma unroll
                for (int dt = 0; dt < 2; ++dt)
#pragma unroll
                    for (int i = 0; i < 16; ++i) O[dt][i] = 0.f;
                if (need_imp) {
#pragma unroll
                    for (int i = 0; i < 8; ++i) impl[i * 64 + lane] = 0.f;
                    WSYNC(); }
#pragma unroll 1
                for (int kt = 0; kt < ntile; ++kt) {
                    read_tile<true>(RW, krd, vrd, kf, vf, false); if (kt + 1 < ntile) dma_tile<true>(RW, Kb, 32 * (kt + 1), koff, Vt, voff);
                    const f32x16 S = qk_tile(kf, qf);
                    float p[16];
#pragma unroll
                    for (int i = 0; i < 16; ++i) { const int n = 32 * kt + (i & 3) + 8 * (i >> 2) + 4 * h; p[i] = n < nvq ? __builtin_amdgcn_exp2f(S[i] - ms) * inv : 0.f; }
                    if (need_imp) {
                        float val[4];
#pragma unroll
                        for (int t = 0; t < 4; ++t) { const float sp = 0.5f * p[4 * t + 3]; const float base = (p[4 * t] + p[4 * t + 1]) + (p[4 * t + 2] + sp); const float rv = other_half(sp, h);
                            val[t] = base + (h ? rv : carry); carry = h ? 0.f : rv; }
#pragma unroll
                        for (int t = 0; t < 4; ++t) { float v = val[t]; v += dpp_f<0xB1>(v); v += dpp_f<0x4E>(v); if (g == 0) impl[ql * 64 + 8 * kt + 2 * t + h] = v; }
                    }
                    pv_tile(p, vf, O);
                }
#pragma unroll
                for (int dt = 0; dt < 2; ++dt)
#pragma unroll
                    for (int i = 0; i < 16; ++i) out[dt][i] = O[dt][i] * g0;
                if (need_imp) {
                    WSYNC();
#pragma unroll 1
                    for (int q = 0; q < 8; ++q) { const float v = impl[q * 64 + lane]; const bool forced = lane == 0 || lane == cur || lane == cur - 1; impl[q * 64 + lane] = lane > cur ? -INFINITY : (forced ? 1e9f : v); }
                    WSYNC();
                    umask = 0ull;
#pragma unroll 1
                    for (int q = 0; q < 8; ++q) { const float sc = impl[q * 64 + lane]; int rank = 0;
#pragma unroll 4
                        for (int i4 = 0; i4 < 16; ++i4) { const f32x4 o = *(const LAS f32x4*)(impl + q * 64 + 4 * i4);
                            rank += (o.x > sc || (o.x == sc && 4 * i4 + 0 < lane)) ? 1 : 0; rank += (o.y > sc || (o.y == sc && 4 * i4 + 1 < lane)) ? 1 : 0;
                            rank += (o.z > sc || (o.z == sc && 4 * i4 + 2 < lane)) ? 1 : 0; rank += (o.w > sc || (o.w == sc && 4 * i4 + 3 < lane)) ? 1 : 0; }
                        const unsigned long long mk = __ballot(lane <= cur && rank < 16);
                        umask |= mk; if (ql == q) mymask = mk; }
                    WSYNC();
                }
            }
        }
        {
            const bf16* Kb = (const bf16*)(ws + WS_KS) + (size_t)(b * 3 + kvh) * SEQ * 64; const bf16* Vt = (const bf16*)(ws + WS_VST) + (size_t)(b * 3 + kvh) * 128 * 2048;
            float m = -INFINITY, ls = 0.f;
#pragma unroll
            for (int dt = 0; dt < 2; ++dt)
#pragma unroll
                for (int i = 0; i < 16; ++i) O[dt][i] = 0.f;
            unsigned long long um = umask; int hf = 0;
#define SEL_NEXT(have, jb, key0) do { have = um != 0ull; if (have) { jb = __builtin_ctzll(um); key0 = 64 * jb + 32 * hf; if (hf == 0 && 64 * jb + 32 <= qpw) hf = 1; else { hf = 0; um &= um - 1ull; } } } while (0)
            bool h0, h1; int j0 = 0, k0 = 0, j1 = 0, k1 = 0, sl = 0;
            SEL_NEXT(h0, j0, k0); if (h0) dma_tile<true>(RW, Kb, k0, koff, Vt, voff);
            SEL_NEXT(h1, j1, k1); if (h1) dma_tile<true>(RW + 8192, Kb, k1, koff, Vt, voff);
#pragma unroll 1
            while (h0) {
                read_tile<true>(RW + sl * 8192, krd, vrd, kf, vf, h1);
                bool h2; int j2 = 0, k2 = 0; SEL_NEXT(h2, j2, k2); if (h2) dma_tile<true>(RW + sl * 8192, Kb, k2, koff, Vt, voff);
                f32x16 S = qk_tile(kf, qf);
                att_rest(S, vf, k0, h, j0 == cur, -0x7fffffff, qp, (mymask >> j0) & 1ull, m, ls, O);
                h0 = h1; j0 = j1; k0 = k1; h1 = h2; j1 = j2; k1 = k2; sl ^= 1;
            }
#undef SEL_NEXT
            const float sc = g1 / fmaxf(ls, 1.17549435e-38f);
#pragma unroll
            for (int dt = 0; dt < 2; ++dt)
#pragma unroll
                for (int i = 0; i < 16; ++i) out[dt][i] += O[dt][i] * sc;
        }
        {
            const bf16* Kb = (const bf16*)(ws + WS_KW) + (size_t)(b * 3 + kvh) * SEQ * 64; const bf16* Vt = (const bf16*)(ws + WS_VWT) + (size_t)(b * 3 + kvh) * 128 * 2048;
            float m = -INFINITY, ls = 0.f;
#pragma unroll
            for (int dt = 0; dt < 2; ++dt)
#pragma unroll
                for (int i = 0; i < 16; ++i) O[dt][i] = 0.f;
            const int q0w = tile0 + 8 * wave; const int lo = q0w - 511 > 0 ? q0w - 511 : 0;
            const int tEnd = (q0w + 7) >> 5; int t = lo >> 5;
            dma_tile<true>(RW, Kb, 32 * t, koff, Vt, voff); if (t + 1 <= tEnd) dma_tile<true>(RW + 8192, Kb, 32 * (t + 1), koff, Vt, voff);
            int sl = 0;
#pragma unroll 1
            for (; t <= tEnd; ++t) {
                read_tile<true>(RW + sl * 8192, krd, vrd, kf, vf, t + 1 <= tEnd);
                if (t + 2 <= tEnd) dma_tile<true>(RW + sl * 8192, Kb, 32 * (t + 2), koff, Vt, voff);
                f32x16 S = qk_tile(kf, qf);
                att_rest(S, vf, 32 * t, h, !(32 * t >= q0w + 7 - 511 && 32 * t + 31 <= q0w), qp - 511, qp, true, m, ls, O);
                sl ^= 1;
            }
            const float sc = g2 / fmaxf(ls, 1.17549435e-38f);
            bf16* op = CAT + mq * DM + DRW + DPOOL + head * 64 + 4 * h;
#pragma unroll
            for (int dt = 0; dt < 2; ++dt)
#pragma unroll
                for (int t2 = 0; t2 < 4; ++t2) { u32x2 w; w.x = cvtpk(out[dt][4 * t2] + O[dt][4 * t2] * sc, out[dt][4 * t2 + 1] + O[dt][4 * t2 + 1] * sc); w.y = cvtpk(out[dt][4 * t2 + 2] + O[dt][4 * t2 + 2] * sc, out[dt][4 * t2 + 3] + O[dt][4 * t2 + 3] * sc);
                    *(u32x2*)(op + 32 * dt + 8 * t2) = w; }
        }
    }
}

__device__ __forceinline__ void phase_rwkv_out(const Args& a, int l, int gw, int NGW, int lane) {
    OPQ_SI(gw); OPQ_V(lane);
    unsigned char* ws = a.ws + opaque0(); const float* YS = (const float*)(ws + WS_YS); const float* vV = (const float*)(ws + WS_SV + 5 * SV_STRIDE); const float* vG = (const float*)(ws + WS_G); const float* SC = (const float*)(ws + WS_SC);
    const float* gng = INPTR(a, I_GNG) + (size_t)l * DRW; const float* gnb = INPTR(a, I_GNB) + (size_t)l * DRW; bf16* CAT = (bf16*)(ws + WS_CAT);
    for (int id0 = gw * 4; id0 < MTOK * 12; id0 += NGW * 4) {
        float y[4], vv[4], gg[4], bc[4]; int cc[4], mm[4]; size_t oo[4];
#pragma unroll
        for (int e = 0; e < 4; ++e) { const int id = id0 + e, m = id / 12, h = id - m * 12; cc[e] = h * 64 + lane; mm[e] = m; oo[e] = (size_t)m * DRW + cc[e]; y[e] = YS[oo[e]]; vv[e] = vV[oo[e]]; gg[e] = vG[oo[e]]; bc[e] = SC[((size_t)m * 12 + h) * 4 + 2]; }
#pragma unroll
        for (int e = 0; e < 4; ++e) { const float mean = wave_sum(y[e]) * (1.f / 64.f); const float d = y[e] - mean; const float var = wave_sum(d * d) * (1.f / 64.f);
            const float yn = d * (1.f / sqrtf(var + GN_EPS)) * gng[cc[e]] + gnb[cc[e]];
            CAT[(size_t)mm[e] * DM + cc[e]] = (bf16)f2bf((yn + bc[e] * vv[e]) * gg[e]); } }
}

template <int PHMASK> __global__ void __launch_bounds__(NTHR, 2) fwd(Args args) {
    extern __shared__ __attribute__((aligned(16))) unsigned char lds_raw[];
    LAS unsigned char* lds = (LAS unsigned char*)lds_raw;
    const int tid = threadIdx.x, lane = tid & 63, wave = __builtin_amdgcn_readfirstlane(tid >> 6);
    const int G = gridDim.x, bid = blockIdx.x; const int gw = bid * NWAVES + wave, NGW = G * NWAVES;
    unsigned char* ws = args.ws;
    for (int u = tid; u < (LDS_BYTES - LDS_SCRATCH) / 4; u += NTHR) ((LAS unsigned*)(lds + LDS_SCRATCH))[u] = 0u;
    __syncthreads();
    const int lo = args.ph_lo, hi = args.ph_hi;
    XcdBarrier bar; bar.bar = (unsigned*)(ws + WS_CTL) + 4096; bar.x = 0; bar.st = nullptr;
    if (hi - lo > 1) bar = xcd_barrier_post((unsigned*)(ws + WS_CTL) + 4096, (volatile LAS unsigned*)(lds + MISC_OFF) + 8);
#define IN(k) (lo <= (k) && (k) < hi)
#define PHEN(j) (((PHMASK) >> (j)) & 1)

#define SEAM(k) do { if ((k) + 1 < hi) xcd_barrier(bar); } while (0)
    bf16* XB = (bf16*)(ws + WS_XB); bf16* Hb = (bf16*)(ws + WS_H); float* Y = (float*)(ws + WS_YR); const float* AUX = (const float*)(ws + WS_AUX); float* Pm = (float*)(ws + WS_P); bf16* CAT = (bf16*)(ws + WS_CAT);

    if (PHEN(0) && IN(0)) { phase_prologue(args, bid * NTHR + tid, G * NTHR); SEAM(0); }
    for (int l = 0; l < NLAYER; ++l) {
        const int pb = 1 + 14 * l;
        for (int rep = 0; rep < (((REP_MASK) >> 1) & 1 ? 2 : 1); ++rep) if (PHEN(1) && IN(pb + 0)) { phase_wconv(args, l, lds, gw, NGW, wave, lane); SEAM(pb + 0); }
        for (int rep = 0; rep < (((REP_MASK) >> 2) & 1 ? 2 : 1); ++rep) if (PHEN(2) && IN(pb + 1)) {
            pg8::Gemm g{XB, (const bf16*)(ws + WS_WUP1), MTOK, NUP, DM}; pg8::StaticOrder S; S.init(MTOK, NUP, G, bid); pg8::EpiSwiGLU E{Hb, DFF, AUX, 3 * l - 1, l * 2 * GWN};
            pg8::gemm_phase<pg8::EpiSwiGLU, pg8::StaticOrder, true, true>(lds, g, S, E); SEAM(pb + 1); }
        for (int rep = 0; rep < (((REP_MASK) >> 3) & 1 ? 2 : 1); ++rep) if (PHEN(3) && IN(pb + 2)) {
            pg8::Gemm g{Hb, (const bf16*)(ws + WS_WDN1), MTOK, DM, DFF}; pg8::StaticOrder S; S.init(MTOK, DM, G, bid); pg8::EpiResid E{l == 0 ? INPTR(args, I_X) : Y, Y, XB, DM, ALPHA, 0.5f, 3 * l - 1, 3 * l};
            pg8::gemm_phase<pg8::EpiResid, pg8::StaticOrder, true, true>(lds, g, S, E); SEAM(pb + 2); }
        for (int rep = 0; rep < (((REP_MASK) >> 4) & 1 ? 2 : 1); ++rep) if (false && PHEN(4) && IN(pb + 3)) { phase_ln(Y, INPTR(args, I_LN1G) + (size_t)l * DM, INPTR(args, I_LN1B) + (size_t)l * DM, nullptr, XB, (float*)AUX, gw, NGW, lane); SEAM(pb + 3); }
        for (int rep = 0; rep < (((REP_MASK) >> 5) & 1 ? 2 : 1); ++rep) if (PHEN(5) && IN(pb + 4)) {
            pg8::Gemm g{XB, (const bf16*)(ws + WS_WIN), MTOK, INP, DM}; pg8::StaticOrder S; S.init(MTOK, INP, G, bid); pg8::EpiF32 E{Pm, INP, AUX, 3 * l, l * 2 * GWN + NUP};
            pg8::gemm_phase<pg8::EpiF32, pg8::StaticOrder, true, true>(lds, g, S, E); SEAM(pb + 4); }
        for (int rep = 0; rep < (((REP_MASK) >> 6) & 1 ? 2 : 1); ++rep) if (PHEN(6) && IN(pb + 5)) { phase_m1(args, l, lds, bid, G, tid, wave, lane); SEAM(pb + 5); }
        for (int rep = 0; rep < (((REP_MASK) >> 7) & 1 ? 2 : 1); ++rep) if (PHEN(7) && IN(pb + 6)) { phase_scan_prep(args, lds, gw, NGW, wave, lane); SEAM(pb + 6); }
        for (int rep = 0; rep < (((REP_MASK) >> 8) & 1 ? 2 : 1); ++rep) if (PHEN(8) && IN(pb + 7)) { for (int r2 = 0; r2 < (((REP_MASK) >> 20) & 1 ? 2 : 1); ++r2) { if (bid < 96 && wave == 0) scan_seq(args, lds, bid, lane); } for (int r3 = 0; r3 < (((REP_MASK) >> 21) & 1 ? 2 : 1); ++r3) if (!(bid < 96 && wave == 1)) phase_nsa(args, l + 4 * rep + 8 * r3, l, lds, wave, lane); SEAM(pb + 7); }
        for (int rep = 0; rep < (((REP_MASK) >> 9) & 1 ? 2 : 1); ++rep) if (PHEN(9) && IN(pb + 8)) { phase_rwkv_out(args, l, gw, NGW, lane); SEAM(pb + 8); }
        for (int rep = 0; rep < (((REP_MASK) >> 10) & 1 ? 2 : 1); ++rep) if (PHEN(10) && IN(pb + 9)) {
            pg8::Gemm g{CAT, (const bf16*)(ws + WS_WOUT), MTOK, DM, DM}; pg8::StaticOrder S; S.init(MTOK, DM, G, bid); pg8::EpiResid E{Y, Y, XB, DM, ALPHA, 1.0f, 3 * l, 3 * l + 1};
            pg8::gemm_phase<pg8::EpiResid, pg8::StaticOrder, true, true>(lds, g, S, E); SEAM(pb + 9); }
        for (int rep = 0; rep < (((REP_MASK) >> 11) & 1 ? 2 : 1); ++rep) if (false && PHEN(11) && IN(pb + 10)) { phase_ln(Y, INPTR(args, I_LN2G) + (size_t)l * DM, INPTR(args, I_LN2B) + (size_t)l * DM, nullptr, XB, (float*)AUX, gw, NGW, lane); SEAM(pb + 10); }
        for (int rep = 0; rep < (((REP_MASK) >> 12) & 1 ? 2 : 1); ++rep) if (PHEN(12) && IN(pb + 11)) {
            pg8::Gemm g{XB, (const bf16*)(ws + WS_WUP2), MTOK, NUP, DM}; pg8::StaticOrder S; S.init(MTOK, NUP, G, bid); pg8::EpiSwiGLU E{Hb, DFF, AUX, 3 * l + 1, l * 2 * GWN + NUP + INP};
            pg8::gemm_phase<pg8::EpiSwiGLU, pg8::StaticOrder, true, true>(lds, g, S, E); SEAM(pb + 11); }
        for (int rep = 0; rep < (((REP_MASK) >> 13) & 1 ? 2 : 1); ++rep) if (PHEN(13) && IN(pb + 12)) {
            pg8::Gemm g{Hb, (const bf16*)(ws + WS_WDN2), MTOK, DM, DFF}; pg8::StaticOrder S; S.init(MTOK, DM, G, bid); pg8::EpiResid E{Y, Y, XB, DM, ALPHA, 0.5f, 3 * l + 1, 3 * l + 2};
            pg8::gemm_phase<pg8::EpiResid, pg8::StaticOrder, true, true>(lds, g, S, E); SEAM(pb + 12); }
        for (int rep = 0; rep < (((REP_MASK) >> 14) & 1 ? 2 : 1); ++rep) if (l == NLAYER - 1 && PHEN(14) && IN(pb + 13)) { phase_ln(Y, INPTR(args, I_LN3G) + (size_t)l * DM, INPTR(args, I_LN3B) + (size_t)l * DM, args.out, XB, (float*)(ws + WS_SC), gw, NGW, lane); SEAM(pb + 13); }
    }
#undef IN
#undef SEAM
}

#ifndef ONE_MASK
#define ONE_MASK 0xFFFFF
#endif
#ifndef MK_ONE_LAUNCH
#define MK_ONE_LAUNCH 1
#endif
typedef void (*kern_t)(Args);
extern "C" void kernel_launch(void* const* d_in, const int* in_sizes, int n_in, void* d_out, int out_size, void* d_ws, size_t ws_size, hipStream_t stream) {
    static int grid = 0;
#if MK_ONE_LAUNCH
    static const kern_t kerns[1] = {fwd<ONE_MASK>};
    constexpr int NK = 1;
#else
    static const kern_t kerns[15] = {fwd<1 << 0>, fwd<1 << 1>, fwd<1 << 2>, fwd<1 << 3>, fwd<1 << 4>, fwd<1 << 5>, fwd<1 << 6>, fwd<1 << 7>, fwd<1 << 8>, fwd<1 << 9>, fwd<1 << 10>, fwd<1 << 11>, fwd<1 << 12>, fwd<1 << 13>, fwd<1 << 14>};
    constexpr int NK = 15;
#endif
    if (grid == 0) {
        if (n_in != 34 || out_size != MTOK * DM || ws_size < WS_END) { fprintf(stderr, "kernel_launch: unexpected shapes (n_in %d, out %d, ws %zu; need ws >= %zu)\n", n_in, out_size, ws_size, (size_t)WS_END); grid = -1; return; }
        int dev = 0, cus = 0;
        if (hipGetDevice(&dev) != hipSuccess || hipDeviceGetAttribute(&cus, hipDeviceAttributeMultiprocessorCount, dev) != hipSuccess) { grid = -1; return; }
        for (int i = 0; i < NK; ++i) if (hipFuncSetAttribute((const void*)kerns[i], hipFuncAttributeMaxDynamicSharedMemorySize, LDS_BYTES) != hipSuccess) { fprintf(stderr, "kernel_launch: hipFuncSetAttribute failed\n"); grid = -1; return; }
        int per_cu = 0;
        if (hipOccupancyMaxActiveBlocksPerMultiprocessor(&per_cu, (const void*)kerns[0], NTHR, LDS_BYTES) != hipSuccess || per_cu < 1) fprintf(stderr, "kernel_launch: occupancy query says %d blocks per CU\n", per_cu);
        (void)hipGetLastError();
        grid = cus;
    }
    if (grid < 0) return;
    (void)hipMemsetAsync((char*)d_ws + WS_CTL, 0, CTL_ZERO_BYTES, stream);
    (void)hipMemsetAsync((char*)d_ws + WS_AUX, 0, AUX_ZERO_BYTES, stream);
    Args a{};
    for (int i = 0; i < 34; ++i) a.in[i] = (const float*)d_in[i];
    a.out = (float*)d_out; a.ws = (unsigned char*)d_ws;
#if MK_ONE_LAUNCH
    a.ph_lo = 0; a.ph_hi = NPH;
    hipLaunchKernelGGL(kerns[0], dim3(grid), dim3(NTHR), LDS_BYTES, stream, a);
#else
#ifndef HOST_REP
#define HOST_REP 0
#endif
    for (int k = 0; k < NPH; ++k) { a.ph_lo = k; a.ph_hi = k + 1; const int j = k == 0 ? 0 : (k - 1) % 14 + 1;
        for (int rep = 0; rep < (((HOST_REP) >> j) & 1 ? 2 : 1); ++rep) {
            if (rep && j == 8) (void)hipMemsetAsync((char*)d_ws + WS_CTL + (8192 + 64 * ((k - 1) / 14)) * 4, 0, 256, stream);
            hipLaunchKernelGGL(kerns[j], dim3(grid), dim3(NTHR), LDS_BYTES, stream, a); } }
#endif
}
```

Measured before the change: 13.92 ms.

## Store residual as bf16 plus bf8 remainder and prefetch epilogue params into LDS

```diff
diff --git a/kernel.hip b/kernel.hip
--- a/kernel.hip
+++ b/kernel.hip
@@ -33,25 +33,31 @@
 typedef float f32x2 __attribute__((ext_vector_type(2)));
 constexpr int A_MT = 16384, A_DM = 2048, A_GWBW = 12 * A_MT * 2, A_GWN = 27136, A_LNGB = A_GWBW + 4 * 2 * A_GWN;
 #define PG8_GAS __attribute__((address_space(1)))
+__device__ __forceinline__ float quad16_sum(float x) { float a = x, b = x; asm volatile("s_nop 1\n\tv_permlane16_swap_b32 %0, %1" : "+v"(a), "+v"(b)); float y = a + b, c = y, d = y; asm volatile("s_nop 1\n\tv_permlane32_swap_b32 %0, %1" : "+v"(c), "+v"(d)); return c + d; }
 template <class T> __device__ __forceinline__ PG8_GAS T* uni_ptr(T* p) { const unsigned long long v = (unsigned long long)p; const unsigned lo = __builtin_amdgcn_readfirstlane((unsigned)v), hi = __builtin_amdgcn_readfirstlane((unsigned)(v >> 32)); return (PG8_GAS T*)(((unsigned long long)hi << 32) | lo); }
 __device__ __forceinline__ f32x2 ln_stats(const float* aux, int q, int row) { const f32x2 s = *(const f32x2*)(aux + ((size_t)q * A_MT + row) * 2); const float mean = s.x * (1.0f / A_DM);
     const float var = s.y * (1.0f / A_DM) - mean * mean; return (f32x2){mean, 1.0f / sqrtf(var + 1e-5f)}; }
 struct EpiSwiGLU {
-    static constexpr bool PERM = true, AFTER_DRAIN = false;
+    static constexpr bool PERM = true, AFTER_DRAIN = false, PREFETCH = true;
     bf16_t* H; int ldh; const float* aux; int q, gwo;
+    __device__ __forceinline__ void prefetch(const Unit& u, PG8_LAS unsigned char* xl, int wid, int lane) const {
+        const int w = wid & 3, qq = q < 0 ? 0 : q; const PG8_GAS float* au = uni_ptr(aux);
+        const PG8_GAS float* src = w < 2 ? au + ((size_t)qq * A_MT + u.pm * BM) * 2 + (w * 64 + lane) * 4
+                                         : au + A_GWBW + gwo + (w == 3 ? A_GWN : 0) + (lane >= 32 ? 5504 : 0) + u.pn * HALF + (lane & 31) * 4;
+        __builtin_amdgcn_global_load_lds((const unsigned*)src, (PG8_LAS unsigned*)(xl + wid * 1024), 16, 0, 0);
+    }
     __device__ __forceinline__ void operator()(const f32x4 (&acc)[2][2][4][2], const Unit& u, int wr, int wc, int fr, int fq, PG8_LAS unsigned char* xl) const {
         const int row0 = u.pm * BM + wr * 64 + fr, col0 = u.pn * HALF + wc * 32 + 8 * fq;
-        const float* gwa = aux + A_GWBW + gwo + col0; const float* stp = aux + ((size_t)(q < 0 ? 0 : q) * A_MT + row0) * 2;
         f32x4 ga[2], gb[2], ba[2], bb[2]; f32x2 sr[8];
 #pragma unroll
         for (int n = 0; n < 2; ++n) { ga[n] = (f32x4){0.f, 0.f, 0.f, 0.f}; gb[n] = ga[n]; ba[n] = ga[n]; bb[n] = ga[n]; }
 #pragma unroll
         for (int k = 0; k < 8; ++k) sr[k] = (f32x2){0.f, (float)A_DM * (1.0f - 1e-5f)};
-        if (q >= 0) {
-#pragma unroll
-            for (int n = 0; n < 2; ++n) { ga[n] = *(const f32x4*)(gwa + 4 * n); gb[n] = *(const f32x4*)(gwa + 5504 + 4 * n); ba[n] = *(const f32x4*)(gwa + A_GWN + 4 * n); bb[n] = *(const f32x4*)(gwa + A_GWN + 5504 + 4 * n); }
-#pragma unroll
-            for (int k = 0; k < 8; ++k) sr[k] = *(const f32x2*)(stp + ((k >> 2) * HALF + (k & 3) * 16) * 2);
+        if (q >= 0) { const PG8_LAS float* cv = (const PG8_LAS float*)(xl + 2048) + wc * 32 + 8 * fq; const PG8_LAS float* rs = (const PG8_LAS float*)xl + (wr * 64 + fr) * 2;
+#pragma unroll
+            for (int n = 0; n < 2; ++n) { ga[n] = *(const PG8_LAS f32x4*)(cv + 4 * n); gb[n] = *(const PG8_LAS f32x4*)(cv + 128 + 4 * n); ba[n] = *(const PG8_LAS f32x4*)(cv + 256 + 4 * n); bb[n] = *(const PG8_LAS f32x4*)(cv + 384 + 4 * n); }
+#pragma unroll
+            for (int k = 0; k < 8; ++k) sr[k] = *(const PG8_LAS f32x2*)(rs + ((k >> 2) * HALF + (k & 3) * 16) * 2);
         }
         asm volatile("" ::: "memory");
 #pragma unroll
@@ -70,67 +76,78 @@
     }
 };
 struct EpiResid {
-    static constexpr bool PERM = false, AFTER_DRAIN = false;
-    const float* X; float* Y; bf16_t* YB; int ldc; float alpha, s; int qp, qn;
+    static constexpr bool PERM = true, AFTER_DRAIN = false, PREFETCH = false;
+    float* Y; bf16_t* YB; unsigned char* L8; float* YF; int ldc; float alpha, s; int qp, qn; int wy;
     __device__ __forceinline__ void operator()(const f32x4 (&acc)[2][2][4][2], const Unit& u, int wr, int wc, int fr, int fq, PG8_LAS unsigned char* xl) const {
-        const int urow0 = __builtin_amdgcn_readfirstlane(u.pm * BM + wr * 64), ucol0 = __builtin_amdgcn_readfirstlane(u.pn * BM + wc * 32); const unsigned lob = (unsigned)(fr * ldc + 4 * fq) * 4u;
+        const int urow0 = __builtin_amdgcn_readfirstlane(u.pm * BM + wr * 64), ucol0 = __builtin_amdgcn_readfirstlane(u.pn * BM + wc * 32); const unsigned lob = (unsigned)(fr * ldc + 8 * fq) * 4u;
         float al_ = alpha, sc_ = s; asm volatile("" : "+s"(al_), "+s"(sc_));
-        const PG8_GAS float* Xu = uni_ptr(X); PG8_GAS float* Yu = uni_ptr(Y); PG8_GAS bf16_t* YBu = uni_ptr(YB);
-        PG8_GAS float* aux = Yu + (size_t)A_MT * A_DM; const PG8_GAS float* lng = aux + A_LNGB + (size_t)(qp < 0 ? 0 : qp) * 2 * A_DM + ucol0 + 4 * fq; const PG8_GAS float* lnb = lng + A_DM;
-        PG8_LAS float* wl = (PG8_LAS float*)(xl + (wr * 4 + wc) * 2048); PG8_LAS float* wacc = wl + 256;
+        PG8_GAS float* Yu = uni_ptr(Y); PG8_GAS bf16_t* YBu = uni_ptr(YB); PG8_GAS unsigned char* L8u = uni_ptr(L8); PG8_GAS float* YFu = uni_ptr(YF);
+        PG8_GAS float* aux = Yu + (size_t)A_MT * A_DM; const PG8_GAS float* lng = aux + A_LNGB + (size_t)(qp < 0 ? 0 : qp) * 2 * A_DM + ucol0 + 8 * fq; const PG8_GAS float* lnb = lng + A_DM;
+        PG8_LAS float* wl = (PG8_LAS float*)(xl + (wr * 4 + wc) * 2048); float t1[2] = {0.f, 0.f}, t2[2] = {0.f, 0.f};
 #pragma unroll
         for (int e = 0; e < 2; ++e) { const int k = 2 * fq + e, j = 16 * k + fr; f32x2 st = {0.f, 1.f};
             if (qp >= 0) { const f32x2 sr = *(const PG8_GAS f32x2*)(aux + ((size_t)qp * A_MT + urow0 + (k >> 2) * HALF + (k & 3) * 16 + fr) * 2); const float mean = sr.x * (1.0f / A_DM);
                 st.x = mean; st.y = 1.0f / sqrtf(sr.y * (1.0f / A_DM) - mean * mean + 1e-5f); }
-            *(PG8_LAS f32x2*)(wl + 2 * j) = st; *(PG8_LAS f32x2*)(wacc + 2 * j) = (f32x2){0.f, 0.f}; }
+            *(PG8_LAS f32x2*)(wl + 2 * j) = st; }
         asm volatile("s_waitcnt lgkmcnt(0)" ::: "memory");
+        typedef unsigned u32x2_ __attribute__((ext_vector_type(2)));
 #pragma unroll
         for (int c = 0; c < 4; ++c) { const int ai = c >> 1, bj = c & 1;
             f32x4 gv[2], bv[2];
 #pragma unroll
             for (int n = 0; n < 2; ++n) { gv[n] = (f32x4){1.f, 1.f, 1.f, 1.f}; bv[n] = (f32x4){0.f, 0.f, 0.f, 0.f}; }
+            u32x4 xb[4]; u32x2_ xl8[4];
             if (qp >= 0) {
 #pragma unroll
-                for (int n = 0; n < 2; ++n) { gv[n] = *(const PG8_GAS f32x4*)(lng + bj * HALF + n * 16); bv[n] = *(const PG8_GAS f32x4*)(lnb + bj * HALF + n * 16); } }
-            f32x4 xv[4][2];
-#pragma unroll
-            for (int m = 0; m < 4; ++m) { int ur = urow0 + ai * HALF + m * 16; asm volatile("" : "+s"(ur));
-#pragma unroll
-                for (int n = 0; n < 2; ++n) xv[m][n] = *(const PG8_GAS f32x4*)((const PG8_GAS char*)(Xu + (size_t)ur * ldc + ucol0 + bj * HALF + n * 16) + lob); }
+                for (int n = 0; n < 2; ++n) { gv[n] = *(const PG8_GAS f32x4*)(lng + bj * HALF + n * 4); bv[n] = *(const PG8_GAS f32x4*)(lnb + bj * HALF + n * 4); } }
+#pragma unroll
+            for (int m = 0; m < 4; ++m) { int ur = urow0 + ai * HALF + m * 16; ur = __builtin_amdgcn_readfirstlane(ur); asm volatile("" : "+s"(ur));
+                const size_t eo = (size_t)ur * ldc + ucol0 + bj * HALF; xb[m] = *(const PG8_GAS u32x4*)((const PG8_GAS char*)(YBu + eo) + (lob >> 1)); xl8[m] = *(const PG8_GAS u32x2_*)(L8u + eo + (lob >> 2)); }
             asm volatile("" ::: "memory");
 #pragma unroll
-            for (int m = 0; m < 4; ++m) { int ur = urow0 + ai * HALF + m * 16; asm volatile("" : "+s"(ur)); const size_t uoff = (size_t)ur * ldc + ucol0 + bj * HALF;
-                const int j = 16 * (ai * 4 + m) + fr; const f32x2 st = *(const PG8_LAS f32x2*)(wl + 2 * j); float p1 = 0.f, p2 = 0.f;
+            for (int m = 0; m < 4; ++m) { int ur = urow0 + ai * HALF + m * 16; ur = __builtin_amdgcn_readfirstlane(ur); asm volatile("" : "+s"(ur)); const size_t uoff = (size_t)ur * ldc + ucol0 + bj * HALF;
+                const int j = 16 * (ai * 4 + m) + fr; const f32x2 st = *(const PG8_LAS f32x2*)(wl + 2 * j); float p1 = 0.f, p2 = 0.f; u32x4 wb; u32x2_ wl8;
 #pragma unroll
                 for (int n = 0; n < 2; ++n) {
-                    const f32x4 x = (xv[m][n] - st.x) * st.y * gv[n] + bv[n];
+                    f32x4 xr; { const unsigned w0 = n ? xb[m].z : xb[m].x, w1 = n ? xb[m].w : xb[m].y; const int lw = (int)(n ? xl8[m].y : xl8[m].x); const f32x2 l0 = __builtin_amdgcn_cvt_pk_f32_bf8(lw, false), l1 = __builtin_amdgcn_cvt_pk_f32_bf8(lw, true);
+                        xr.x = __builtin_bit_cast(float, w0 << 16) + l0.x; xr.y = __builtin_bit_cast(float, w0 & 0xffff0000u) + l0.y; xr.z = __builtin_bit_cast(float, w1 << 16) + l1.x; xr.w = __builtin_bit_cast(float, w1 & 0xffff0000u) + l1.y; }
+                    const f32x4 x = (xr - st.x) * st.y * gv[n] + bv[n];
                     const f32x4 y = x * al_ + acc[ai][bj][m][n] * sc_;
-                    *(PG8_GAS f32x4*)((PG8_GAS char*)(Yu + uoff + n * 16) + lob) = y;
-                    typedef unsigned u32x2_ __attribute__((ext_vector_type(2))); u32x2_ wb; wb.x = cvt_pk_bf16(y.x, y.y); wb.y = cvt_pk_bf16(y.z, y.w); *(PG8_GAS u32x2_*)((PG8_GAS char*)(YBu + uoff + n * 16) + (lob >> 1)) = wb;
+                    if (wy) *(PG8_GAS f32x4*)((PG8_GAS char*)(YFu + uoff + n * 4) + lob) = y;
+                    const unsigned h0 = cvt_pk_bf16(y.x, y.y), h1 = cvt_pk_bf16(y.z, y.w);
+                    int l8 = __builtin_amdgcn_cvt_pk_bf8_f32(y.x - __builtin_bit_cast(float, h0 << 16), y.y - __builtin_bit_cast(float, h0 & 0xffff0000u), 0, false);
+                    l8 = __builtin_amdgcn_cvt_pk_bf8_f32(y.z - __builtin_bit_cast(float, h1 << 16), y.w - __builtin_bit_cast(float, h1 & 0xffff0000u), l8, true);
+                    if (n == 0) { wb.x = h0; wb.y = h1; wl8.x = (unsigned)l8; } else { wb.z = h0; wb.w = h1; wl8.y = (unsigned)l8; }
                     p1 += (y.x + y.y) + (y.z + y.w); p2 += (y.x * y.x + y.y * y.y) + (y.z * y.z + y.w * y.w); }
-                __hip_atomic_fetch_add(wacc + 2 * j, p1, __ATOMIC_RELAXED, __HIP_MEMORY_SCOPE_WORKGROUP); __hip_atomic_fetch_add(wacc + 2 * j + 1, p2, __ATOMIC_RELAXED, __HIP_MEMORY_SCOPE_WORKGROUP); }
+                *(PG8_GAS u32x4*)((PG8_GAS char*)(YBu + uoff) + (lob >> 1)) = wb; *(PG8_GAS u32x2_*)(L8u + uoff + (lob >> 2)) = wl8;
+                p1 = quad16_sum(p1); p2 = quad16_sum(p2); const bool mine = fq == ((ai * 4 + m) >> 1);
+                t1[m & 1] += mine ? p1 : 0.f; t2[m & 1] += mine ? p2 : 0.f; }
             asm volatile("" ::: "memory"); }
-        asm volatile("s_waitcnt lgkmcnt(0)" ::: "memory");
-#pragma unroll
-        for (int e = 0; e < 2; ++e) { const int k = 2 * fq + e, j = 16 * k + fr; const f32x2 t = *(const PG8_LAS f32x2*)(wacc + 2 * j);
+#pragma unroll
+        for (int e = 0; e < 2; ++e) { const int k = 2 * fq + e;
             PG8_GAS float* sp = aux + ((size_t)qn * A_MT + urow0 + (k >> 2) * HALF + (k & 3) * 16 + fr) * 2;
-            __hip_atomic_fetch_add(sp, t.x, __ATOMIC_RELAXED, __HIP_MEMORY_SCOPE_AGENT); __hip_atomic_fetch_add(sp + 1, t.y, __ATOMIC_RELAXED, __HIP_MEMORY_SCOPE_AGENT); }
+            __hip_atomic_fetch_add(sp, __builtin_rintf(t1[e] * 1024.0f) * (1.0f / 1024.0f), __ATOMIC_RELAXED, __HIP_MEMORY_SCOPE_AGENT); __hip_atomic_fetch_add(sp + 1, __builtin_rintf(t2[e] * 64.0f) * (1.0f / 64.0f), __ATOMIC_RELAXED, __HIP_MEMORY_SCOPE_AGENT); }
         asm volatile("s_waitcnt lgkmcnt(0)" ::: "memory");
     }
 };
 struct EpiF32 {
-    static constexpr bool PERM = false, AFTER_DRAIN = false;
+    static constexpr bool PERM = false, AFTER_DRAIN = false, PREFETCH = true;
     float* C; int ldc; const float* aux; int q, gwo;
+    __device__ __forceinline__ void prefetch(const Unit& u, PG8_LAS unsigned char* xl, int wid, int lane) const {
+        const int w = wid & 3; const PG8_GAS float* au = uni_ptr(aux);
+        const PG8_GAS float* src = w < 2 ? au + ((size_t)q * A_MT + u.pm * BM) * 2 + (w * 64 + lane) * 4 : au + A_GWBW + gwo + (w == 3 ? A_GWN : 0) + u.pn * BM + lane * 4;
+        __builtin_amdgcn_global_load_lds((const unsigned*)src, (PG8_LAS unsigned*)(xl + wid * 1024), 16, 0, 0);
+    }
     __device__ __forceinline__ void operator()(const f32x4 (&acc)[2][2][4][2], const Unit& u, int wr, int wc, int fr, int fq, PG8_LAS unsigned char* xl) const {
         const int row0 = u.pm * BM + wr * 64 + fr, col0 = u.pn * BM + wc * 32 + 4 * fq;
-        const float* gw = aux + A_GWBW + gwo + col0; const float* stp = aux + ((size_t)q * A_MT + row0) * 2;
+        const PG8_LAS float* cv = (const PG8_LAS float*)(xl + 2048) + wc * 32 + 4 * fq; const PG8_LAS float* rs = (const PG8_LAS float*)xl + (wr * 64 + fr) * 2;
         f32x4 g4[2][2], b4[2][2]; f32x2 sr[8];
 #pragma unroll
         for (int bj = 0; bj < 2; ++bj)
 #pragma unroll
-            for (int n = 0; n < 2; ++n) { g4[bj][n] = *(const f32x4*)(gw + bj * HALF + n * 16); b4[bj][n] = *(const f32x4*)(gw + A_GWN + bj * HALF + n * 16); }
-#pragma unroll
-        for (int k = 0; k < 8; ++k) sr[k] = *(const f32x2*)(stp + ((k >> 2) * HALF + (k & 3) * 16) * 2);
+            for (int n = 0; n < 2; ++n) { g4[bj][n] = *(const PG8_LAS f32x4*)(cv + bj * HALF + n * 16); b4[bj][n] = *(const PG8_LAS f32x4*)(cv + 256 + bj * HALF + n * 16); }
+#pragma unroll
+        for (int k = 0; k < 8; ++k) sr[k] = *(const PG8_LAS f32x2*)(rs + ((k >> 2) * HALF + (k & 3) * 16) * 2);
         asm volatile("" ::: "memory");
 #pragma unroll
         for (int ai = 0; ai < 2; ++ai)
@@ -207,6 +224,7 @@
             const char* a2 = last ? nA : cA + (size_t)(t + 2) * kstep; const char* b2 = last ? nB : cB + (size_t)(t + 2) * kstep;
             const char* a3 = a2 + kstep; const char* b3 = b2 + kstep;
             if (last && has_next) S.a_ready(nxt);
+            if constexpr (Epi::PREFETCH) { if (last) E.prefetch(cur, lds + STAGE_BYTES, wid, lane); }
             if constexpr (SP2) {
             PG8_LDB(B0, 0, 0); PG8_LDB(B1, 0, 1); PG8_SCHED; PG8_LDA(At, 0, 0); PG8_STAGE(PG8_SA(1, 1), a1 + hstep, voffA);
             PG8_WAIT_V(8); PG8_WAIT_L(0); PG8_BAR; PG8_MMA(0, 0, At, B0); PG8_MMA(0, 1, At, B1); PG8_BAR; PG8_SCHED;
@@ -303,6 +321,7 @@
 constexpr size_t WS_W1T = WS_PWT + 4 * 128 * 128 * 2, WS_W2CT = WS_W1T + 2 * 256 * 2048 * 2, WS_CBIAS = WS_W2CT + 2 * 64 * 256 * 2;
 constexpr size_t WS_SPREC = 1073 * MiB;
 constexpr size_t SPREC_BYTES = 15360, WS_YR = WS_SPREC + (size_t)NB * 12 * 256 * SPREC_BYTES + MiB;
+constexpr size_t WS_XL8 = WS_YR;
 constexpr int GWN = NUP + INP + NUP;
 constexpr size_t WS_AUX = WS_YR + 128 * MiB;
 constexpr size_t AUX_ST = 0, AUX_GWBW = AUX_ST + (size_t)12 * MTOK * 2 * 4, AUX_ZERO_BYTES = AUX_GWBW + (size_t)NLAYER * 2 * GWN * 4, AUX_LNGB = (AUX_ZERO_BYTES + 255) & ~(size_t)255;
@@ -407,7 +426,7 @@
     __syncthreads();
 }
 
-struct Args { const float* in[34]; float* out; unsigned char* ws; int ph_lo, ph_hi; };
+struct Args { const float* in[34]; float* out; unsigned char* ws; int ph_lo, ph_hi, rep; };
 __device__ __forceinline__ int opaque0() { int z = 0; asm volatile("" : "+s"(z)); return z; }
 #define OPQ_S(x) asm volatile("" : "+s"(x))
 #define OPQ_SI(x) do { (x) = __builtin_amdgcn_readfirstlane(x); asm volatile("" : "+s"(x)); } while (0)
@@ -428,7 +447,8 @@
         for (int e = 0; e < 4; ++e) { sg[e] += __shfl_xor(sg[e], 16); sg[e] += __shfl_xor(sg[e], 32); sb[e] += __shfl_xor(sb[e], 16); sb[e] += __shfl_xor(sb[e], 32); }
         if (rq == 0 && ok) {
 #pragma unroll
-            for (int e = 0; e < 4; ++e) { __hip_atomic_fetch_add((GAS float*)gwp + n + e, sg[e], __ATOMIC_RELAXED, __HIP_MEMORY_SCOPE_AGENT); __hip_atomic_fetch_add((GAS float*)gwp + GWN + n + e, sb[e], __ATOMIC_RELAXED, __HIP_MEMORY_SCOPE_AGENT); } } }
+            for (int e = 0; e < 4; ++e) {
+                __hip_atomic_fetch_add((GAS float*)gwp + n + e, __builtin_rintf(sg[e] * 65536.0f) * (1.0f / 65536.0f), __ATOMIC_RELAXED, __HIP_MEMORY_SCOPE_AGENT); __hip_atomic_fetch_add((GAS float*)gwp + GWN + n + e, __builtin_rintf(sb[e] * 65536.0f) * (1.0f / 65536.0f), __ATOMIC_RELAXED, __HIP_MEMORY_SCOPE_AGENT); } } }
     LDS_WAIT();
     const int c = lane & 7;
 #pragma unroll
@@ -443,7 +463,7 @@
     OPQ_SI(gw); OPQ_SI(wave); OPQ_V(lane);
     LAS float* scr = (LAS float*)(lds + wave * 16640);
     unsigned char* ws = a.ws + opaque0();
-    float* gwl = (float*)(ws + WS_AUX + AUX_GWBW) + (size_t)l * 2 * GWN;
+    float* gwl = a.rep ? (float*)(ws + WS_END - MiB) : (float*)(ws + WS_AUX + AUX_GWBW) + (size_t)l * 2 * GWN;
     {
         const int gt = gw * 64 + lane; if (gt < 3 * 2 * (DM / 4)) { const int j = gt / (2 * (DM / 4)), r2 = gt - j * 2 * (DM / 4), isb = r2 / (DM / 4), c4_ = r2 - isb * (DM / 4);
             const float* src = (j == 0 ? (isb ? INPTR(a, I_LN1B) : INPTR(a, I_LN1G)) : j == 1 ? (isb ? INPTR(a, I_LN2B) : INPTR(a, I_LN2G)) : (isb ? INPTR(a, I_LN3B) : INPTR(a, I_LN3G))) + (size_t)l * DM;
@@ -480,7 +500,10 @@
 __device__ __forceinline__ void phase_prologue(const Args& a, int gtid, int NGT) {
     OPQ_V(gtid);
     const f32x4* x4 = (const f32x4*)INPTR(a, I_X); u32x2* xb = (u32x2*)(a.ws + WS_XB);
-    for (size_t i = gtid; i < (size_t)MTOK * DM / 4; i += NGT) { const f32x4 v = x4[i]; u32x2 o; o.x = pk2(v.x, v.y); o.y = pk2(v.z, v.w); xb[i] = o; }
+    int* xl8 = (int*)(a.ws + WS_XL8);
+    for (size_t i = gtid; i < (size_t)MTOK * DM / 4; i += NGT) { const f32x4 v = x4[i]; u32x2 o; o.x = pk2(v.x, v.y); o.y = pk2(v.z, v.w); xb[i] = o;
+        int w = __builtin_amdgcn_cvt_pk_bf8_f32(v.x - __builtin_bit_cast(float, o.x << 16), v.y - __builtin_bit_cast(float, o.x & 0xffff0000u), 0, false);
+        w = __builtin_amdgcn_cvt_pk_bf8_f32(v.z - __builtin_bit_cast(float, o.y << 16), v.w - __builtin_bit_cast(float, o.y & 0xffff0000u), w, true); xl8[i] = w; }
     f32x2* rope = (f32x2*)(a.ws + WS_ROPE);
     for (int i = gtid; i < SEQ * 8; i += NGT) { const int s = i >> 3, k = i & 7;
         const float inv = powf(500000.0f, -(float)k * 0.125f); const float ang = (float)s * inv;
@@ -1118,6 +1141,9 @@
             CAT[(size_t)mm[e] * DM + cc[e]] = (bf16)f2bf((yn + bc[e] * vv[e]) * gg[e]); } }
 }
 
+#ifndef PROBE_MODE
+#define PROBE_MODE 0
+#endif
 template <int PHMASK> __global__ void __launch_bounds__(NTHR, 2) fwd(Args args) {
     extern __shared__ __attribute__((aligned(16))) unsigned char lds_raw[];
     LAS unsigned char* lds = (LAS unsigned char*)lds_raw;
@@ -1133,7 +1159,7 @@
 #define PHEN(j) (((PHMASK) >> (j)) & 1)
 
 #define SEAM(k) do { if ((k) + 1 < hi) xcd_barrier(bar); } while (0)
-    bf16* XB = (bf16*)(ws + WS_XB); bf16* Hb = (bf16*)(ws + WS_H); float* Y = (float*)(ws + WS_YR); const float* AUX = (const float*)(ws + WS_AUX); float* Pm = (float*)(ws + WS_P); bf16* CAT = (bf16*)(ws + WS_CAT);
+    bf16* XB = (bf16*)(ws + WS_XB); bf16* Hb = (bf16*)(ws + WS_H); float* Y = (float*)(ws + WS_YR); unsigned char* XL8 = ws + WS_XL8; float* YF = (float*)(ws + WS_P); const float* AUX = (const float*)(ws + WS_AUX); float* Pm = (float*)(ws + WS_P); bf16* CAT = (bf16*)(ws + WS_CAT);
 
     if (PHEN(0) && IN(0)) { phase_prologue(args, bid * NTHR + tid, G * NTHR); SEAM(0); }
     for (int l = 0; l < NLAYER; ++l) {
@@ -1143,7 +1169,7 @@
             pg8::Gemm g{XB, (const bf16*)(ws + WS_WUP1), MTOK, NUP, DM}; pg8::StaticOrder S; S.init(MTOK, NUP, G, bid); pg8::EpiSwiGLU E{Hb, DFF, AUX, 3 * l - 1, l * 2 * GWN};
             pg8::gemm_phase<pg8::EpiSwiGLU, pg8::StaticOrder, true, true>(lds, g, S, E); SEAM(pb + 1); }
         for (int rep = 0; rep < (((REP_MASK) >> 3) & 1 ? 2 : 1); ++rep) if (PHEN(3) && IN(pb + 2)) {
-            pg8::Gemm g{Hb, (const bf16*)(ws + WS_WDN1), MTOK, DM, DFF}; pg8::StaticOrder S; S.init(MTOK, DM, G, bid); pg8::EpiResid E{l == 0 ? INPTR(args, I_X) : Y, Y, XB, DM, ALPHA, 0.5f, 3 * l - 1, 3 * l};
+            pg8::Gemm g{Hb, (const bf16*)(ws + WS_WDN1), MTOK, DM, DFF}; pg8::StaticOrder S; S.init(MTOK, DM, G, bid); pg8::EpiResid E{Y, XB, XL8, YF, DM, ALPHA, 0.5f, 3 * l - 1, 3 * l, 0};
             pg8::gemm_phase<pg8::EpiResid, pg8::StaticOrder, true, true>(lds, g, S, E); SEAM(pb + 2); }
         for (int rep = 0; rep < (((REP_MASK) >> 4) & 1 ? 2 : 1); ++rep) if (false && PHEN(4) && IN(pb + 3)) { phase_ln(Y, INPTR(args, I_LN1G) + (size_t)l * DM, INPTR(args, I_LN1B) + (size_t)l * DM, nullptr, XB, (float*)AUX, gw, NGW, lane); SEAM(pb + 3); }
         for (int rep = 0; rep < (((REP_MASK) >> 5) & 1 ? 2 : 1); ++rep) if (PHEN(5) && IN(pb + 4)) {
@@ -1154,16 +1180,16 @@
         for (int rep = 0; rep < (((REP_MASK) >> 8) & 1 ? 2 : 1); ++rep) if (PHEN(8) && IN(pb + 7)) { for (int r2 = 0; r2 < (((REP_MASK) >> 20) & 1 ? 2 : 1); ++r2) { if (bid < 96 && wave == 0) scan_seq(args, lds, bid, lane); } for (int r3 = 0; r3 < (((REP_MASK) >> 21) & 1 ? 2 : 1); ++r3) if (!(bid < 96 && wave == 1)) phase_nsa(args, l + 4 * rep + 8 * r3, l, lds, wave, lane); SEAM(pb + 7); }
         for (int rep = 0; rep < (((REP_MASK) >> 9) & 1 ? 2 : 1); ++rep) if (PHEN(9) && IN(pb + 8)) { phase_rwkv_out(args, l, gw, NGW, lane); SEAM(pb + 8); }
         for (int rep = 0; rep < (((REP_MASK) >> 10) & 1 ? 2 : 1); ++rep) if (PHEN(10) && IN(pb + 9)) {
-            pg8::Gemm g{CAT, (const bf16*)(ws + WS_WOUT), MTOK, DM, DM}; pg8::StaticOrder S; S.init(MTOK, DM, G, bid); pg8::EpiResid E{Y, Y, XB, DM, ALPHA, 1.0f, 3 * l, 3 * l + 1};
+            pg8::Gemm g{CAT, (const bf16*)(ws + WS_WOUT), MTOK, DM, DM}; pg8::StaticOrder S; S.init(MTOK, DM, G, bid); pg8::EpiResid E{Y, XB, XL8, YF, DM, ALPHA, 1.0f, 3 * l, 3 * l + 1, 0};
             pg8::gemm_phase<pg8::EpiResid, pg8::StaticOrder, true, true>(lds, g, S, E); SEAM(pb + 9); }
         for (int rep = 0; rep < (((REP_MASK) >> 11) & 1 ? 2 : 1); ++rep) if (false && PHEN(11) && IN(pb + 10)) { phase_ln(Y, INPTR(args, I_LN2G) + (size_t)l * DM, INPTR(args, I_LN2B) + (size_t)l * DM, nullptr, XB, (float*)AUX, gw, NGW, lane); SEAM(pb + 10); }
         for (int rep = 0; rep < (((REP_MASK) >> 12) & 1 ? 2 : 1); ++rep) if (PHEN(12) && IN(pb + 11)) {
             pg8::Gemm g{XB, (const bf16*)(ws + WS_WUP2), MTOK, NUP, DM}; pg8::StaticOrder S; S.init(MTOK, NUP, G, bid); pg8::EpiSwiGLU E{Hb, DFF, AUX, 3 * l + 1, l * 2 * GWN + NUP + INP};
             pg8::gemm_phase<pg8::EpiSwiGLU, pg8::StaticOrder, true, true>(lds, g, S, E); SEAM(pb + 11); }
         for (int rep = 0; rep < (((REP_MASK) >> 13) & 1 ? 2 : 1); ++rep) if (PHEN(13) && IN(pb + 12)) {
-            pg8::Gemm g{Hb, (const bf16*)(ws + WS_WDN2), MTOK, DM, DFF}; pg8::StaticOrder S; S.init(MTOK, DM, G, bid); pg8::EpiResid E{Y, Y, XB, DM, ALPHA, 0.5f, 3 * l + 1, 3 * l + 2};
+            pg8::Gemm g{Hb, (const bf16*)(ws + WS_WDN2), MTOK, DM, DFF}; pg8::StaticOrder S; S.init(MTOK, DM, G, bid); pg8::EpiResid E{Y, XB, XL8, YF, DM, ALPHA, 0.5f, 3 * l + 1, 3 * l + 2, l == NLAYER - 1};
             pg8::gemm_phase<pg8::EpiResid, pg8::StaticOrder, true, true>(lds, g, S, E); SEAM(pb + 12); }
-        for (int rep = 0; rep < (((REP_MASK) >> 14) & 1 ? 2 : 1); ++rep) if (l == NLAYER - 1 && PHEN(14) && IN(pb + 13)) { phase_ln(Y, INPTR(args, I_LN3G) + (size_t)l * DM, INPTR(args, I_LN3B) + (size_t)l * DM, args.out, XB, (float*)(ws + WS_SC), gw, NGW, lane); SEAM(pb + 13); }
+        for (int rep = 0; rep < (((REP_MASK) >> 14) & 1 ? 2 : 1); ++rep) if (l == NLAYER - 1 && PHEN(14) && IN(pb + 13)) { phase_ln(YF, INPTR(args, I_LN3G) + (size_t)l * DM, INPTR(args, I_LN3B) + (size_t)l * DM, args.out, XB, (float*)(ws + WS_SC), gw, NGW, lane); SEAM(pb + 13); }
     }
 #undef IN
 #undef SEAM
@@ -1211,6 +1237,6 @@
     for (int k = 0; k < NPH; ++k) { a.ph_lo = k; a.ph_hi = k + 1; const int j = k == 0 ? 0 : (k - 1) % 14 + 1;
         for (int rep = 0; rep < (((HOST_REP) >> j) & 1 ? 2 : 1); ++rep) {
             if (rep && j == 8) (void)hipMemsetAsync((char*)d_ws + WS_CTL + (8192 + 64 * ((k - 1) / 14)) * 4, 0, 256, stream);
-            hipLaunchKernelGGL(kerns[j], dim3(grid), dim3(NTHR), LDS_BYTES, stream, a); } }
+            a.rep = rep; hipLaunchKernelGGL(kerns[j], dim3(grid), dim3(NTHR), LDS_BYTES, stream, a); } }
 #endif
 }
```

After: 13.57 ms. -2.5%, faster.
